# Kernel optimization log

Measured on AMD Instinct MI355X. Metric: run time of the kernel, lower is better.

## Reference

```python
"""Hybrid post-norm decoder trunk: DEPTH layers, each a single parallel-branch token-mixing sub-layer.

Each layer applies one combined input projection to the residual stream h (B, S, D_MODEL). Its columns
feed four causal token mixers, each of width MIX_WIDTH with its own SiLU gate path:
  A: differential attention, with a T5 relative-position bias table shared by all layers
  B: HGRN2 chunkwise gated linear recurrence with state expansion and a per-layer forget lower bound
  C: RWKV-7 time mixing: token shift, LoRA decay, value residual, delta-rule vector state
  D: stick-breaking attention, strictly causal, no positional encoding
Each branch is projected up to D_MODEL and the branches are merged by per-channel sigmoid gates
computed from h. One output projection follows, then the DeepNorm residual
h <- LayerNorm(alpha * h + out).
Input x: (BATCH, SEQ, D_MODEL) float32. Output: (BATCH, SEQ, D_MODEL).
"""
import math
import jax, jax.numpy as jnp
from jax import lax
import numpy as np

D_MODEL = 2048
BATCH = 4
SEQ = 4096
DEPTH = 4

MIX_WIDTH = D_MODEL // 2
N_BRANCH = 4
Q_BLOCK = 128
DA_QK_DIM = 64
DA_V_DIM = 2 * DA_QK_DIM
DA_HEADS = MIX_WIDTH // DA_V_DIM
HG_DK = 128
HG_DV = 128
HG_HEADS = MIX_WIDTH // HG_DK
HG_CHUNK = 64
RW_HEAD = 64
RW_HEADS = MIX_WIDTH // RW_HEAD
RW_W_RANK = 64
RW_A_RANK = 64
RW_V_RANK = 32
RW_LN_EPS = 64e-5
SB_DIM = 128
SB_HEADS = MIX_WIDTH // SB_DIM
REL_BUCKETS = 32
REL_MAX_DIST = 128
LN_EPS = 1e-5
RMS_EPS = 1e-6
DEEPNORM_ALPHA = (2 * DEPTH) ** 0.25
DEEPNORM_BETA = (8 * DEPTH) ** -0.25

RW_MIX = 3 * MIX_WIDTH + RW_W_RANK + RW_A_RANK
COL_SIZES = (
    DA_HEADS * 2 * DA_QK_DIM, DA_HEADS * 2 * DA_QK_DIM, DA_HEADS * DA_V_DIM, MIX_WIDTH,
    HG_HEADS * HG_DK, HG_HEADS * HG_DK, HG_HEADS * HG_DV, MIX_WIDTH,
    RW_MIX, MIX_WIDTH,
    SB_HEADS * SB_DIM, SB_HEADS * SB_DIM, SB_HEADS * SB_DIM, MIX_WIDTH,
    N_BRANCH * D_MODEL,
)
IN_COLS = sum(COL_SIZES)
SPLIT_POINTS = tuple(int(c) for c in np.cumsum(COL_SIZES)[:-1])
RW_SPLITS = (MIX_WIDTH, 2 * MIX_WIDTH, 3 * MIX_WIDTH, 3 * MIX_WIDTH + RW_W_RANK)
MERGE_SPLITS = tuple(D_MODEL * i for i in range(1, N_BRANCH))


def layer_norm(x, g, b, eps=LN_EPS):
    xf = x.astype(jnp.float32)
    mu = jnp.mean(xf, -1, keepdims=True)
    var = jnp.mean(jnp.square(xf - mu), -1, keepdims=True)
    return ((xf - mu) * lax.rsqrt(var + eps) * g + b).astype(x.dtype)


def rms_norm(x, g, eps=RMS_EPS):
    xf = x.astype(jnp.float32)
    return (xf * lax.rsqrt(jnp.mean(xf * xf, -1, keepdims=True) + eps) * g).astype(x.dtype)


def token_shift(z):
    return jnp.pad(z[:, :-1], ((0, 0), (1, 0), (0, 0)))


def t5_bucket(dist):
    max_exact = REL_BUCKETS // 2
    n = jnp.maximum(dist, 0)
    nf = jnp.maximum(n, 1).astype(jnp.float32)
    large = max_exact + (jnp.log(nf / max_exact) / math.log(REL_MAX_DIST / max_exact)
                         * (REL_BUCKETS - max_exact)).astype(jnp.int32)
    large = jnp.minimum(large, REL_BUCKETS - 1)
    return jnp.where(n < max_exact, n, large)


def diff_attention(q, k, v, rel_table, lam, subln_g, layer):
    B, S, H, _, Dk = q.shape
    Dv = v.shape[-1]
    lam_init = 0.8 - 0.6 * math.exp(-0.3 * layer)
    lamf = lam.astype(jnp.float32)
    lam_full = jnp.exp(jnp.sum(lamf[0] * lamf[1])) - jnp.exp(jnp.sum(lamf[2] * lamf[3])) + lam_init
    nb = S // Q_BLOCK
    qb = q.reshape(B, nb, Q_BLOCK, H, 2, Dk).transpose(1, 0, 2, 3, 4, 5)
    kpos = jnp.arange(S)
    scale = Dk ** -0.5

    def block(args):
        qi, bi = args
        qpos = bi * Q_BLOCK + jnp.arange(Q_BLOCK)
        dist = qpos[:, None] - kpos[None, :]
        bias = rel_table[t5_bucket(dist)].astype(jnp.float32).transpose(2, 0, 1)
        s = jnp.einsum('bqhmd,bkhmd->bhmqk', qi, k).astype(jnp.float32) * scale + bias[None, :, None]
        s = jnp.where((dist >= 0)[None, None, None], s, -jnp.inf)
        p = jax.nn.softmax(s, axis=-1)
        a = p[:, :, 0] - lam_full * p[:, :, 1]
        return jnp.einsum('bhqk,bkhd->bqhd', a.astype(v.dtype), v)

    o = lax.map(block, (qb, jnp.arange(nb)))
    o = o.transpose(1, 0, 2, 3, 4).reshape(B, S, H, Dv)
    o = rms_norm(o, subln_g) * (1.0 - lam_init)
    return o.reshape(B, S, H * Dv)


def hgrn2_chunked(q, log_f, k, i):
    B, S, H, Dk = q.shape
    Dv = i.shape[-1]
    nc = S // HG_CHUNK
    f32 = jnp.float32

    def to_chunks(t):
        return t.astype(f32).reshape(B, nc, HG_CHUNK, H, t.shape[-1]).transpose(1, 0, 3, 2, 4)

    causal = jnp.tril(jnp.ones((HG_CHUNK, HG_CHUNK), dtype=bool))[:, :, None]

    def step(state, xs):
        qc, lfc, kc, ic = xs
        b = jnp.cumsum(lfc, axis=2)
        inter = jnp.einsum('bhcd,bhde->bhce', qc * jnp.exp(b), state)
        diff = b[:, :, :, None, :] - b[:, :, None, :, :]
        decay = jnp.exp(jnp.where(causal, diff, -jnp.inf))
        scores = jnp.sum(qc[:, :, :, None, :] * decay * kc[:, :, None, :, :], axis=-1)
        intra = jnp.einsum('bhts,bhse->bhte', scores, ic)
        b_last = b[:, :, -1:, :]
        state = (jnp.exp(b_last[:, :, 0, :])[..., None] * state
                 + jnp.einsum('bhsd,bhse->bhde', kc * jnp.exp(b_last - b), ic))
        return state, inter + intra

    state0 = jnp.zeros((B, H, Dk, Dv), f32)
    _, o = lax.scan(step, state0, (to_chunks(q), to_chunks(log_f), to_chunks(k), to_chunks(i)))
    return o.transpose(1, 0, 3, 2, 4).reshape(B, S, H, Dv)


def rwkv7_scan(r, w, k, v, a, b):
    B, S, H, N = r.shape

    def step(state, xs):
        rt, wt, kt, vt, at, bt = xs
        sa = jnp.einsum('bhvk,bhk->bhv', state, at)
        state = state * wt[:, :, None, :] + sa[..., None] * bt[:, :, None, :] + vt[..., None] * kt[:, :, None, :]
        return state, jnp.einsum('bhvk,bhk->bhv', state, rt)

    xs = tuple(t.transpose(1, 0, 2, 3) for t in (r, w, k, v, a, b))
    _, o = lax.scan(step, jnp.zeros((B, H, N, N), jnp.float32), xs)
    return o.transpose(1, 0, 2, 3)


def rwkv7_branch(zm, zg, v_gate_logit, v_first, mu, w0, w2, a0, a2, k_k, k_a, r_k, lnx_g, lnx_b):
    B, S, _ = zm.shape
    dt = zm.dtype
    f32 = jnp.float32
    zm = (zm + (token_shift(zm) - zm) * mu).astype(f32)
    r, k, v, wd, ad = jnp.split(zm, RW_SPLITS, axis=-1)
    w_log = -jax.nn.softplus(-(w0 + jnp.tanh(wd) @ w2)) - 0.5
    decay = jnp.exp(-jnp.exp(w_log))
    a = jax.nn.sigmoid(a0 + ad @ a2)
    if v_first is None:
        v_first = v
    else:
        v = v + (v_first - v) * jax.nn.sigmoid(v_gate_logit.astype(f32))

    def hd(t):
        return t.reshape(B, S, RW_HEADS, RW_HEAD)

    kk = hd(k * k_k)
    kk = kk / jnp.maximum(jnp.sqrt(jnp.sum(kk * kk, -1, keepdims=True)), 1e-12)
    k = k * (1.0 + (a - 1.0) * k_a)
    rh, kh, vh, ah = hd(r), hd(k), hd(v), hd(a)
    o = rwkv7_scan(rh, hd(decay), kh, vh, -kk, kk * ah)
    mu_o = jnp.mean(o, -1, keepdims=True)
    var_o = jnp.mean(jnp.square(o - mu_o), -1, keepdims=True)
    g_h = lnx_g.reshape(RW_HEADS, RW_HEAD)
    b_h = lnx_b.reshape(RW_HEADS, RW_HEAD)
    o = (o - mu_o) * lax.rsqrt(var_o + RW_LN_EPS) * g_h + b_h
    o = o + jnp.sum(rh * kh * r_k, -1, keepdims=True) * vh
    y = o.reshape(B, S, MIX_WIDTH).astype(dt) * jax.nn.silu(zg)
    return y, v_first


def stick_breaking_attention(q, k, v):
    B, S, H, D = q.shape
    nb = S // Q_BLOCK
    qb = q.reshape(B, nb, Q_BLOCK, H, D).transpose(1, 0, 2, 3, 4)
    kpos = jnp.arange(S)
    scale = D ** -0.5

    def block(args):
        qi, bi = args
        qpos = bi * Q_BLOCK + jnp.arange(Q_BLOCK)
        strict = (qpos[:, None] > kpos[None, :])[None, None]
        z = jnp.einsum('bqhd,bkhd->bhqk', qi, k).astype(jnp.float32) * scale
        log_beta = jax.nn.log_sigmoid(z)
        log_keep = jnp.where(strict, jax.nn.log_sigmoid(-z), 0.0)
        between = lax.cumsum(log_keep, axis=3, reverse=True) - log_keep
        wgt = jnp.where(strict, jnp.exp(log_beta + between), 0.0)
        return jnp.einsum('bhqk,bkhd->bqhd', wgt.astype(v.dtype), v)

    o = lax.map(block, (qb, jnp.arange(nb)))
    return o.transpose(1, 0, 2, 3, 4).reshape(B, S, H * D)


def setup_inputs(seed: int = 0) -> dict:
    key = jax.random.key(seed)
    ks = jax.random.split(key, 32)
    nrm = jax.random.normal
    f32 = jnp.float32
    L1 = DEPTH - 1
    return {
        'x': nrm(ks[0], (BATCH, SEQ, D_MODEL), f32),
        'w_in': nrm(ks[1], (DEPTH, D_MODEL, IN_COLS), f32) * D_MODEL ** -0.5,
        'rel_bias': nrm(ks[2], (REL_BUCKETS, DA_HEADS), f32) * 0.5,
        'da_lambda': nrm(ks[3], (DEPTH, 4, DA_QK_DIM), f32) * 0.1,
        'da_subln': 1.0 + 0.02 * nrm(ks[4], (DEPTH, DA_V_DIM), f32),
        'hg_lower': nrm(ks[5], (DEPTH, HG_HEADS * HG_DK), f32) * 0.5,
        'hg_norm': 1.0 + 0.02 * nrm(ks[6], (DEPTH, HG_DV), f32),
        'rw_mu': jax.random.uniform(ks[7], (DEPTH, RW_MIX), f32),
        'rw_w0': jax.random.uniform(ks[8], (DEPTH, MIX_WIDTH), f32, -6.0, -1.0),
        'rw_w2': nrm(ks[9], (DEPTH, RW_W_RANK, MIX_WIDTH), f32) * 0.1 * RW_W_RANK ** -0.5,
        'rw_a0': nrm(ks[10], (DEPTH, MIX_WIDTH), f32) * 0.1,
        'rw_a2': nrm(ks[11], (DEPTH, RW_A_RANK, MIX_WIDTH), f32) * 0.5 * RW_A_RANK ** -0.5,
        'rw_v1': nrm(ks[12], (L1, D_MODEL, RW_V_RANK), f32) * D_MODEL ** -0.5,
        'rw_v_mu': jax.random.uniform(ks[13], (L1, RW_V_RANK), f32),
        'rw_v0': 1.0 + 0.1 * nrm(ks[14], (L1, MIX_WIDTH), f32),
        'rw_v2': nrm(ks[15], (L1, RW_V_RANK, MIX_WIDTH), f32) * 0.5 * RW_V_RANK ** -0.5,
        'rw_kk': 0.85 + 0.05 * nrm(ks[16], (DEPTH, MIX_WIDTH), f32),
        'rw_ka': 1.0 + 0.05 * nrm(ks[17], (DEPTH, MIX_WIDTH), f32),
        'rw_rk': nrm(ks[18], (DEPTH, RW_HEADS, RW_HEAD), f32) * 0.1,
        'rw_lnx_g': 1.0 + 0.02 * nrm(ks[19], (DEPTH, MIX_WIDTH), f32),
        'rw_lnx_b': 0.02 * nrm(ks[20], (DEPTH, MIX_WIDTH), f32),
        'w_branch': nrm(ks[21], (DEPTH, N_BRANCH, MIX_WIDTH, D_MODEL), f32) * MIX_WIDTH ** -0.5,
        'w_out': nrm(ks[22], (DEPTH, D_MODEL, D_MODEL), f32) * D_MODEL ** -0.5 * DEEPNORM_BETA,
        'ln_g': 1.0 + 0.02 * nrm(ks[23], (DEPTH, D_MODEL), f32),
        'ln_b': 0.02 * nrm(ks[24], (DEPTH, D_MODEL), f32),
    }


def reference(x, w_in, rel_bias, da_lambda, da_subln, hg_lower, hg_norm, rw_mu, rw_w0, rw_w2, rw_a0,
              rw_a2, rw_v1, rw_v_mu, rw_v0, rw_v2, rw_kk, rw_ka, rw_rk, rw_lnx_g, rw_lnx_b,
              w_branch, w_out, ln_g, ln_b):
    B, S, _ = x.shape
    f32 = jnp.float32
    lbs = jnp.cumsum(jax.nn.softmax(hg_lower.astype(f32), axis=0), axis=0)
    lbs = lbs - lbs[0:1]
    h = x
    v_first = None
    for l in range(DEPTH):
        z = h @ w_in[l]
        (a_q, a_k, a_v, a_g, h_q, h_f, h_i, h_g, r_mix, r_g,
         s_q, s_k, s_v, s_g, m_g) = jnp.split(z, SPLIT_POINTS, axis=-1)

        y_a = diff_attention(a_q.reshape(B, S, DA_HEADS, 2, DA_QK_DIM), a_k.reshape(B, S, DA_HEADS, 2, DA_QK_DIM),
                             a_v.reshape(B, S, DA_HEADS, DA_V_DIM), rel_bias, da_lambda[l], da_subln[l], l)
        y_a = y_a * jax.nn.silu(a_g)

        lb = lbs[l]
        zf = h_f.astype(f32)
        log_f = jnp.logaddexp(jnp.log(lb), jnp.log1p(-lb) + jax.nn.log_sigmoid(zf))
        k_in = (1.0 - lb) * jax.nn.sigmoid(-zf)
        o_h = hgrn2_chunked(h_q.reshape(B, S, HG_HEADS, HG_DK), log_f.reshape(B, S, HG_HEADS, HG_DK),
                            k_in.reshape(B, S, HG_HEADS, HG_DK), h_i.reshape(B, S, HG_HEADS, HG_DV))
        y_b = rms_norm(o_h, hg_norm[l]).reshape(B, S, MIX_WIDTH).astype(h.dtype) * jax.nn.silu(h_g)

        if l == 0:
            v_gate_logit = None
        else:
            vd = h @ rw_v1[l - 1]
            vd = vd + (token_shift(vd) - vd) * rw_v_mu[l - 1]
            v_gate_logit = rw_v0[l - 1] + vd @ rw_v2[l - 1]
        y_c, v_first = rwkv7_branch(r_mix, r_g, v_gate_logit, v_first, rw_mu[l], rw_w0[l], rw_w2[l], rw_a0[l],
                                    rw_a2[l], rw_kk[l], rw_ka[l], rw_rk[l], rw_lnx_g[l], rw_lnx_b[l])

        y_d = stick_breaking_attention(s_q.reshape(B, S, SB_HEADS, SB_DIM), s_k.reshape(B, S, SB_HEADS, SB_DIM),
                                       s_v.reshape(B, S, SB_HEADS, SB_DIM)) * jax.nn.silu(s_g)

        gates = jnp.split(m_g, MERGE_SPLITS, axis=-1)
        branches = (y_a, y_b, y_c, y_d)
        merged = jax.nn.sigmoid(gates[0]) * (branches[0] @ w_branch[l, 0])
        for n in range(1, N_BRANCH):
            merged = merged + jax.nn.sigmoid(gates[n]) * (branches[n] @ w_branch[l, n])
        out = merged @ w_out[l]
        h = layer_norm(DEEPNORM_ALPHA * h + out, ln_g[l], ln_b[l])
    return h
```

## Files before the change

kernel.hip:

```cpp
#ifdef EMU
#include "emu.h"
#else
#include <hip/hip_runtime.h>
#include <cstdio>
#include <cstdint>
#endif

#ifndef CFG_D_MODEL
#define CFG_D_MODEL 2048
#endif
#ifndef CFG_BATCH
#define CFG_BATCH 4
#endif
#ifndef CFG_SEQ
#define CFG_SEQ 4096
#endif
#ifndef CFG_DEPTH
#define CFG_DEPTH 4
#endif
constexpr int D = CFG_D_MODEL, NB = CFG_BATCH, S = CFG_SEQ, L = CFG_DEPTH, MIX = D / 2, M = NB * S;
constexpr int AH = MIX / 128, HH = MIX / 128, RH = MIX / 64, SH = MIX / 128;
constexpr int RW_MIX = 3 * MIX + 128;
constexpr int C_AQ = 0, C_AK = MIX, C_AV = 2 * MIX, C_AG = 3 * MIX, C_HQ = 4 * MIX, C_HF = 5 * MIX, C_HI = 6 * MIX, C_HG = 7 * MIX;
constexpr int C_RM = 8 * MIX, C_RG = C_RM + RW_MIX, C_SQ = C_RG + MIX, C_SK = C_SQ + MIX, C_SV = C_SK + MIX, C_SG = C_SV + MIX, C_MG = C_SG + MIX;
constexpr int IN_COLS = C_MG + 4 * D;
constexpr int C_VD = C_MG, CG0 = ((C_MG + 32 + 255) / 256) * 256, NP = CG0 + 4 * D, ZLD = CG0;
constexpr float LN_EPS = 1e-5f, RMS_EPS = 1e-6f, RW_LN_EPS = 64e-5f;
constexpr float LOG2E = 1.4426950408889634f, LN2 = 0.6931471805599453f;

constexpr size_t al256(size_t x) { return (x + 255) & ~(size_t)255; }
constexpr size_t WS_CTL = 0, CTL_BYTES = 1u << 20;
constexpr size_t SM_LAM = CTL_BYTES;
constexpr size_t SM_LB = SM_LAM + 256;
constexpr size_t SM_BT = al256(SM_LB + (size_t)3 * L * MIX * 4);
constexpr size_t SM_W2T = al256(SM_BT + (size_t)AH * 132 * 4);
constexpr size_t SM_A2T = al256(SM_W2T + (size_t)L * MIX * 64 * 2);
constexpr size_t SM_V2T = al256(SM_A2T + (size_t)L * MIX * 64 * 2);
constexpr size_t WS_WIN = al256(SM_V2T + (size_t)L * MIX * 32 * 2);
constexpr size_t WS_WBR = al256(WS_WIN + (size_t)L * NP * D * 2);
constexpr size_t WS_WOUT = al256(WS_WBR + (size_t)L * D * 4 * MIX * 2);
constexpr size_t WS_XN = al256(WS_WOUT + (size_t)L * D * D * 2);
constexpr size_t WS_H = al256(WS_XN + (size_t)M * D * 2);
constexpr size_t WS_Z = al256(WS_H + (size_t)M * D * 4);
constexpr size_t WS_Y = al256(WS_Z + (size_t)M * ZLD * 2);
constexpr size_t WS_RHO = al256(WS_Y + (size_t)M * 4 * MIX * 2);
constexpr size_t WS_P = al256(WS_RHO + (size_t)M * 4 * D * 2);
constexpr size_t WS_MG = al256(WS_P + (size_t)M * 4 * D * 2);
constexpr size_t WS_OUTF = al256(WS_MG + (size_t)M * D * 2);
constexpr size_t WS_VF = al256(WS_OUTF + (size_t)M * D * 4);
constexpr size_t WS_SCI = al256(WS_VF + (size_t)M * MIX * 4);
constexpr size_t WS_SCO = al256(WS_SCI + (size_t)M * MIX * 6 * 4);
constexpr size_t WS_BON = al256(WS_SCO + (size_t)M * MIX * 4);
constexpr size_t HG_CHUNKS = (size_t)NB * (MIX / 128) * (S / 64);
constexpr size_t WS_HGQF = al256(WS_BON + (size_t)M * RH * 4);
constexpr size_t WS_HGIN = al256(WS_HGQF + HG_CHUNKS * 16 * 64 * 16);
constexpr size_t WS_HGDS = al256(WS_HGIN + HG_CHUNKS * 8 * 4 * 64 * 16);
constexpr size_t WS_HGVE = al256(WS_HGDS + HG_CHUNKS * 8 * 8 * 64 * 16);
constexpr size_t WS_HGSF = al256(WS_HGVE + HG_CHUNKS * 256 * 4);
constexpr int FX_T = 4, FX_ROWS = NB * FX_T;
constexpr size_t WS_ZF = al256(WS_HGSF + HG_CHUNKS * 8 * 4 * 64 * 16);
constexpr size_t WS_OEX = al256(WS_ZF + (size_t)FX_ROWS * ZLD * 4);
constexpr size_t WS_OEXC = al256(WS_OEX + (size_t)NB * (MIX / 128) * FX_T * 128 * 4);
constexpr size_t WS_END = al256(WS_OEXC + (size_t)NB * FX_T * MIX * 4);
constexpr size_t WS_RC = WS_P;
static_assert((size_t)NB * (MIX / 64) * (S / 16) * 22784 <= WS_VF - WS_P, "RWKV records fit the aliased region");

typedef unsigned short bf16_t;
typedef short bf16x8 __attribute__((ext_vector_type(8)));
typedef short s16x4 __attribute__((ext_vector_type(4)));
typedef float f32x16 __attribute__((ext_vector_type(16)));
typedef float f32x4 __attribute__((ext_vector_type(4)));
typedef float f32x2 __attribute__((ext_vector_type(2)));
typedef unsigned u32x4 __attribute__((ext_vector_type(4)));
typedef unsigned u32x2 __attribute__((ext_vector_type(2)));
#ifdef EMU
#define DI static inline
#define DM inline
#define LAS
#define GAS
#define WAVE_SYNC() emu_wave_barrier()
#define MFMA32(a, b, c) emu_mfma32(a, b, c)
#define MFMA16(a, b, c) emu_mfma16(a, b, c)
#define TR_READ(p) emu_tr_read((const void*)(p))
#define ROW_ROR(x, n) emu_row_ror(x, n)
#define ANY(p) emu_any(p)
#define RFL(x) (x)
DI float ex2(float x) { return exp2f(x); }
DI float lg2(float x) { return log2f(x); }
DI float frcp(float x) { return 1.f / x; }
DI float frsq(float x) { return 1.f / sqrtf(x); }
DI float u2f(unsigned u) { float f; memcpy(&f, &u, 4); return f; }
DI unsigned f2u(float f) { unsigned u; memcpy(&u, &f, 4); return u; }
#else
#define DI __device__ __forceinline__
#define DM __device__ __forceinline__
#define LAS __attribute__((address_space(3)))
#define GAS __attribute__((address_space(1)))
#define WAVE_SYNC() do { __builtin_amdgcn_fence(__ATOMIC_RELEASE, "wavefront"); __builtin_amdgcn_wave_barrier(); __builtin_amdgcn_fence(__ATOMIC_ACQUIRE, "wavefront"); } while (0)
#define MFMA32(a, b, c) __builtin_amdgcn_mfma_f32_32x32x16_bf16((a), (b), (c), 0, 0, 0)
#define MFMA16(a, b, c) __builtin_amdgcn_mfma_f32_16x16x32_bf16((a), (b), (c), 0, 0, 0)
typedef short v4i16_t __attribute__((ext_vector_type(4)));
#define TR_READ(p) __builtin_bit_cast(s16x4, __builtin_amdgcn_ds_read_tr16_b64_v4i16((LAS v4i16_t*)(p)))
#define ROW_ROR(x, n) __builtin_bit_cast(float, __builtin_amdgcn_update_dpp(0, __builtin_bit_cast(int, (x)), 0x120 + (n), 0xf, 0xf, false))
#define ANY(p) __any(p)
#define RFL(x) __builtin_amdgcn_readfirstlane(x)
DI float ex2(float x) { return __builtin_amdgcn_exp2f(x); }
DI float lg2(float x) { return __builtin_amdgcn_logf(x); }
DI float frcp(float x) { return __builtin_amdgcn_rcpf(x); }
DI float frsq(float x) { return __builtin_amdgcn_rsqf(x); }
DI float u2f(unsigned u) { return __builtin_bit_cast(float, u); }
DI unsigned f2u(float f) { return __builtin_bit_cast(unsigned, f); }
#endif
#ifdef EMU
#define SCHED_FENCE()
#else
#define SCHED_FENCE() __builtin_amdgcn_sched_barrier(0)
#endif
typedef LAS char* lptr;
#ifdef EMU
DI int TID() { return (int)threadIdx.x; }
#else
DI int TID() { int t = (int)threadIdx.x; asm volatile("" : "+v"(t)); return t; }
#endif
DI float bf2f(bf16_t v) { return u2f(((unsigned)v) << 16); }
DI bf16_t f2bf(float f) { unsigned u = f2u(f); return (bf16_t)((u + 0x7fffu + ((u >> 16) & 1u)) >> 16); }
#ifdef EMU
DI unsigned pk2(float lo, float hi) { return (unsigned)f2bf(lo) | ((unsigned)f2bf(hi) << 16); }
#else
typedef __bf16 bf16x2_hw __attribute__((ext_vector_type(2)));
DI unsigned pk2(float lo, float hi) { const f32x2 v = {lo, hi}; return __builtin_bit_cast(unsigned, __builtin_convertvector(v, bf16x2_hw)); }
#endif
DI float bflo(unsigned w) { return u2f(w << 16); }
DI float bfhi(unsigned w) { return u2f(w & 0xffff0000u); }
DI float fexp(float x) { return ex2(x * LOG2E); }
DI float flog(float x) { return lg2(x) * LN2; }
DI float fsigmoid(float x) { return frcp(1.f + fexp(-x)); }
DI float fsilu(float x) { return x * fsigmoid(x); }
DI float fsoftplus(float x) { return fmaxf(x, 0.f) + flog(1.f + fexp(-fabsf(x))); }
DI int crow(int i, int h) { return (i & 3) + 8 * (i >> 2) + 4 * h; }
DI bf16x8 pack8(float a0, float a1, float a2, float a3, float a4, float a5, float a6, float a7) {
    u32x4 w; w.x = pk2(a0, a1); w.y = pk2(a2, a3); w.z = pk2(a4, a5); w.w = pk2(a6, a7); return __builtin_bit_cast(bf16x8, w);
}
DI bf16x8 cat4(s16x4 lo, s16x4 hi) { return __builtin_shufflevector(lo, hi, 0, 1, 2, 3, 4, 5, 6, 7); }

struct Params {
    const float* in[25];
    float* out;
    unsigned char* ws;
};
#ifdef EMU
typedef const Params* KP;
#else
typedef const __attribute__((address_space(4))) Params* KP;
#endif
enum { I_X = 0, I_WIN, I_REL, I_LAM, I_SUBLN, I_HGLOW, I_HGNORM, I_MU, I_W0, I_W2, I_A0, I_A2, I_V1, I_VMU, I_V0, I_V2, I_KK, I_KA, I_RK, I_LNXG, I_LNXB, I_WBR, I_WOUT, I_LNG, I_LNB };
namespace pg8 {
#ifdef EMU
#define PG8_LAS
#else
#define PG8_LAS __attribute__((address_space(3)))
#endif
typedef unsigned short bf16_t;
typedef short bf16x8 __attribute__((ext_vector_type(8)));
typedef float f32x4 __attribute__((ext_vector_type(4)));
typedef unsigned u32x4 __attribute__((ext_vector_type(4)));
constexpr int BM = 256, BK = 64, HALF = 128, HTB = HALF * BK * 2  , STAGE_BYTES = 8 * HTB, NXCD = 8, WGM = 8;

__host__ __device__ __forceinline__ int lds_byte(int r, int c) { const int st = (r >> 4) * 2 + (c >> 5), rr = r & 15, cc = c & 31, ob = rr * 64 + cc * 2; return st * 1024 + (ob ^ (((ob >> 9) & 1) << 5)); }
__host__ __device__ __forceinline__ void stage_rc(int b, int& R, int& C) { const int st = b / 1024, sb = b % 1024, swz = sb ^ (((sb >> 9) & 1) << 5); R = (st >> 1) * 16 + swz / 64; C = (st & 1) * 32 + (swz % 64) / 2; }
__host__ __device__ __forceinline__ int perm32(int rho) { const int n = rho >> 4, i = rho & 15; return 8 * (i >> 2) + 4 * n + (i & 3); }

struct Unit { int pm, pn, ka; };
struct Gemm { const bf16_t* A; const bf16_t* Bt; int M, N, K, lda, ldb; };

struct StaticOrder {
    int nM, nN, nwg, G, c;
    __host__ __device__ void init(int M, int N, int G_, int c_) { nM = M / BM; nN = N / BM; nwg = nM * nN; G = G_; c = c_; }
    __host__ __device__ bool next(int i, Unit& u) const {
        const long L = (long)i * G + c; if (L >= nwg) return false;
        int wgid = (int)L; { const int q = nwg / NXCD, r = nwg % NXCD, xcd = wgid % NXCD, off = wgid / NXCD; wgid = (xcd < r ? xcd * (q + 1) : r * (q + 1) + (xcd - r) * q) + off; }
        const int nig = WGM * nN, gid = wgid / nig, fm = gid * WGM, gsz = (nM - fm) < WGM ? (nM - fm) : WGM;
        u.pm = fm + ((wgid % nig) % gsz); u.pn = (wgid % nig) / gsz; u.ka = 0; return true;
    }
    __device__ __forceinline__ void a_ready(const Unit&) const {}
    __device__ __forceinline__ void done(const Unit&) const {}
};
#ifndef EMU
template <class Epi, class Sched, bool ALIGN_EPI, bool SP2, int LDA, int LDB, int KDIM>
__device__ __forceinline__ void gemm_phase(PG8_LAS unsigned char* lds, const Gemm g, const Sched& S, const Epi& E) {
    const int tid = TID(), wid = __builtin_amdgcn_readfirstlane(tid >> 6), lane = tid & 63, wr = wid >> 2, wc = wid & 3, fr = lane & 15, fq = lane >> 4;
    constexpr int K = KDIM, nt = K / BK;
    unsigned voffA, voffB;
    { int R, C; stage_rc(tid * 16, R, C); const int Rb = Epi::PERM ? ((R & ~31) + perm32(R & 31)) : R;
      voffA = (unsigned)(R * LDA + C) * 2u; voffB = (unsigned)(Rb * LDB + C) * 2u; }
    const size_t qA = (size_t)64 * LDA * 2, qB = (size_t)64 * LDB * 2;
    const size_t kstep = (size_t)(BK * 2);
    const size_t hstepA = (size_t)HALF * LDA * 2, hstepB = (size_t)HALF * LDB * 2;
    const size_t tstepA = 2 * hstepA, tstepB = 2 * hstepB;
    const unsigned ldsw = (unsigned)wid * 1024u;
    const int aoff = lds_byte(wr * 64 + fr, fq * 8), boff = lds_byte(wc * 32 + fr, fq * 8);
#define PG8_SA(b, h) (((b) * 2 + (h)) * HTB)
#define PG8_SB(b, h) ((4 + (b) * 2 + (h)) * HTB)
#define PG8_STAGE_X(bufoff, gbase, voff, q) do { _Pragma("unroll") for (int _i = 0; _i < 2; ++_i) \
        __builtin_amdgcn_global_load_lds((const unsigned*)((const char*)(gbase) + (size_t)_i * (q) + (voff)), (PG8_LAS unsigned*)(lds + (bufoff) + ldsw + _i * 8192), 16, 0, 0); } while (0)
#define PG8_STAGE_A(bufoff, gbase) PG8_STAGE_X(bufoff, gbase, voffA, qA)
#define PG8_STAGE_B(bufoff, gbase) PG8_STAGE_X(bufoff, gbase, voffB, qB)
#define PG8_LDA(dst, b, h) do { _Pragma("unroll") for (int m = 0; m < 4; ++m) _Pragma("unroll") for (int k = 0; k < 2; ++k) dst[m][k] = *(const PG8_LAS bf16x8*)(lds + PG8_SA(b, h) + aoff + m * 2048 + k * 1024); } while (0)
#define PG8_LDB(dst, b, h) do { _Pragma("unroll") for (int n = 0; n < 2; ++n) _Pragma("unroll") for (int k = 0; k < 2; ++k) dst[n][k] = *(const PG8_LAS bf16x8*)(lds + PG8_SB(b, h) + boff + n * 2048 + k * 1024); } while (0)
#define PG8_MMA(ai, bj, At, Bt) do { __builtin_amdgcn_s_setprio(1); _Pragma("unroll") for (int m = 0; m < 4; ++m) _Pragma("unroll") for (int n = 0; n < 2; ++n) _Pragma("unroll") for (int k = 0; k < 2; ++k) \
        acc[ai][bj][m][n] = __builtin_amdgcn_mfma_f32_16x16x32_bf16(Bt[n][k], At[m][k], acc[ai][bj][m][n], 0, 0, 0); __builtin_amdgcn_s_setprio(0); } while (0)
#define PG8_WAIT_V(n) asm volatile("s_waitcnt vmcnt(" #n ")" ::: "memory")
#define PG8_WAIT_L(n) asm volatile("s_waitcnt lgkmcnt(" #n ")" ::: "memory")
#define PG8_BAR __builtin_amdgcn_s_barrier()
#define PG8_SCHED __builtin_amdgcn_sched_barrier(0)
    Unit cur, nxt; int ui = 0;
    if (!S.next(0, cur)) return;
    f32x4 acc[2][2][4][2];
#pragma unroll
    for (int a = 0; a < 2; ++a)
#pragma unroll
        for (int b = 0; b < 2; ++b)
#pragma unroll
            for (int m = 0; m < 4; ++m)
#pragma unroll
                for (int n = 0; n < 2; ++n) acc[a][b][m][n] = (f32x4){0.f, 0.f, 0.f, 0.f};
    bf16x8 At[4][2], B0[2][2], B1[2][2];
    const char* cA = (const char*)g.A + (size_t)cur.pm * tstepA + (size_t)cur.ka * 2; const char* cB = (const char*)g.Bt + (size_t)cur.pn * tstepB;
    S.a_ready(cur);
    if constexpr (SP2) {
        PG8_STAGE_B(PG8_SB(0, 0), cB); PG8_STAGE_B(PG8_SB(0, 1), cB + hstepB); PG8_STAGE_A(PG8_SA(0, 0), cA); PG8_STAGE_A(PG8_SA(0, 1), cA + hstepA);
        if (wr == 1) PG8_BAR;
        PG8_WAIT_V(2); PG8_BAR;
        PG8_STAGE_B(PG8_SB(1, 0), cB + kstep); PG8_STAGE_A(PG8_SA(1, 0), cA + kstep); PG8_STAGE_B(PG8_SB(1, 1), cB + hstepB + kstep);
        PG8_WAIT_V(6); PG8_BAR;
    } else {
        PG8_STAGE_B(PG8_SB(0, 0), cB); PG8_STAGE_A(PG8_SA(0, 0), cA); PG8_STAGE_B(PG8_SB(0, 1), cB + hstepB); PG8_STAGE_A(PG8_SA(0, 1), cA + hstepA);
        if (wr == 1) PG8_BAR;
        PG8_WAIT_V(4); PG8_BAR;
        PG8_STAGE_B(PG8_SB(1, 0), cB + kstep); PG8_STAGE_A(PG8_SA(1, 0), cA + kstep); PG8_STAGE_B(PG8_SB(1, 1), cB + hstepB + kstep);
        PG8_WAIT_V(6); PG8_BAR;
    }
    for (;;) {
        const bool has_next = S.next(ui + 1, nxt);
        const char* nA = has_next ? (const char*)g.A + (size_t)nxt.pm * tstepA + (size_t)nxt.ka * 2 : cA; const char* nB = has_next ? (const char*)g.Bt + (size_t)nxt.pn * tstepB : cB;
        for (int t = 0; t < nt; t += 2) {
            if constexpr (Epi::MIDK > 0) { if (t > 0 && (t % Epi::MIDK) == 0) E.mid(acc, cur, t / Epi::MIDK - 1, wr, wc, fr, fq); }
            const bool last = (t == nt - 2);
            const char* a1 = cA + (size_t)(t + 1) * kstep;
            const char* a2 = last ? nA : cA + (size_t)(t + 2) * kstep; const char* b2 = last ? nB : cB + (size_t)(t + 2) * kstep;
            const char* a3 = a2 + kstep; const char* b3 = b2 + kstep;
            if (last && has_next) S.a_ready(nxt);
            if constexpr (SP2) {
            PG8_LDB(B0, 0, 0); PG8_LDB(B1, 0, 1); PG8_SCHED; PG8_LDA(At, 0, 0); PG8_STAGE_A(PG8_SA(1, 1), a1 + hstepA);
            PG8_WAIT_V(8); PG8_WAIT_L(0); PG8_BAR; PG8_MMA(0, 0, At, B0); PG8_MMA(0, 1, At, B1); PG8_BAR; PG8_SCHED;
            PG8_LDA(At, 0, 1); PG8_STAGE_B(PG8_SB(0, 0), b2); PG8_STAGE_B(PG8_SB(0, 1), b2 + hstepB); PG8_STAGE_A(PG8_SA(0, 0), a2);
            PG8_WAIT_V(8); PG8_WAIT_L(0); PG8_BAR; PG8_MMA(1, 0, At, B0); PG8_MMA(1, 1, At, B1); PG8_BAR; PG8_SCHED;
            PG8_LDB(B0, 1, 0); PG8_LDB(B1, 1, 1); PG8_SCHED; PG8_LDA(At, 1, 0); PG8_STAGE_A(PG8_SA(0, 1), a2 + hstepA);
            PG8_WAIT_V(8); PG8_WAIT_L(0); PG8_BAR; PG8_MMA(0, 0, At, B0); PG8_MMA(0, 1, At, B1); PG8_BAR; PG8_SCHED;
            PG8_LDA(At, 1, 1); PG8_STAGE_B(PG8_SB(1, 0), b3); PG8_STAGE_B(PG8_SB(1, 1), b3 + hstepB); PG8_STAGE_A(PG8_SA(1, 0), a3);
            PG8_WAIT_V(8); PG8_WAIT_L(0); PG8_BAR; PG8_MMA(1, 0, At, B0); PG8_MMA(1, 1, At, B1); PG8_BAR; PG8_SCHED;
            } else {
            PG8_LDB(B0, 0, 0); PG8_SCHED; PG8_LDA(At, 0, 0); PG8_STAGE_A(PG8_SA(1, 1), a1 + hstepA);
            PG8_WAIT_L(8); PG8_BAR; PG8_WAIT_L(0); PG8_MMA(0, 0, At, B0); PG8_BAR; PG8_SCHED;
            PG8_LDB(B1, 0, 1); PG8_STAGE_B(PG8_SB(0, 0), b2);
            PG8_BAR; PG8_WAIT_L(0); PG8_MMA(0, 1, At, B1); PG8_BAR;
            PG8_LDA(At, 0, 1); PG8_STAGE_A(PG8_SA(0, 0), a2);
            PG8_BAR; PG8_WAIT_L(0); PG8_MMA(1, 0, At, B0); PG8_BAR; PG8_SCHED;
            PG8_STAGE_B(PG8_SB(0, 1), b2 + hstepB);
            PG8_WAIT_V(6); PG8_BAR; PG8_MMA(1, 1, At, B1); PG8_BAR;
            PG8_LDB(B0, 1, 0); PG8_SCHED; PG8_LDA(At, 1, 0); PG8_STAGE_A(PG8_SA(0, 1), a2 + hstepA);
            PG8_WAIT_L(8); PG8_BAR; PG8_WAIT_L(0); PG8_MMA(0, 0, At, B0); PG8_BAR; PG8_SCHED;
            PG8_LDB(B1, 1, 1); PG8_STAGE_B(PG8_SB(1, 0), b3);
            PG8_BAR; PG8_WAIT_L(0); PG8_MMA(0, 1, At, B1); PG8_BAR;
            PG8_LDA(At, 1, 1); PG8_STAGE_A(PG8_SA(1, 0), a3);
            PG8_BAR; PG8_WAIT_L(0); PG8_MMA(1, 0, At, B0); PG8_BAR; PG8_SCHED;
            PG8_STAGE_B(PG8_SB(1, 1), b3 + hstepB);
            PG8_WAIT_V(6); PG8_BAR; PG8_MMA(1, 1, At, B1); PG8_BAR;
            }
        }
        if constexpr (ALIGN_EPI) { if (wr == 0) PG8_BAR; }
        if constexpr (!Epi::AFTER_DRAIN) { E(acc, cur, wr, wc, fr, fq); S.done(cur); }
        if (!has_next) break;
#pragma unroll
        for (int a = 0; a < 2; ++a)
#pragma unroll
            for (int b = 0; b < 2; ++b)
#pragma unroll
                for (int m = 0; m < 4; ++m)
#pragma unroll
                    for (int n = 0; n < 2; ++n) acc[a][b][m][n] = (f32x4){0.f, 0.f, 0.f, 0.f};
        cur = nxt; cA = nA; cB = nB; ++ui;
        if constexpr (ALIGN_EPI) { if (wr == 1) PG8_BAR; }
    }
    PG8_WAIT_V(0);
    if constexpr (!ALIGN_EPI) { if (wr == 0) PG8_BAR; }
    PG8_BAR;
    if constexpr (Epi::AFTER_DRAIN) { E.fused(acc, cur, wr, wc, fr, fq, lds, wid, lane); S.done(cur); }
#undef PG8_SA
#undef PG8_SB
#undef PG8_STAGE_X
#undef PG8_STAGE_A
#undef PG8_STAGE_B
#undef PG8_LDA
#undef PG8_LDB
#undef PG8_MMA
#undef PG8_WAIT_V
#undef PG8_WAIT_L
#undef PG8_BAR
#undef PG8_SCHED
}
#endif
}
#ifdef EMU
#define EPI_COORDS()
#else
#define EPI_COORDS() { const int t_ = TID(); const int w_ = RFL(t_ >> 6), l_ = t_ & 63; wr = w_ >> 2; wc = w_ & 3; fr = l_ & 15; fq = l_ >> 4; }
#endif
struct EpiInproj {
    static constexpr bool PERM = true, AFTER_DRAIN = false; static constexpr int MIDK = 0;
    bf16_t* O; int ldc; bf16_t* RHO; int gate_pn0;
    DM void operator()(const f32x4 (&acc)[2][2][4][2], const pg8::Unit& u, int wr, int wc, int fr, int fq) const {
        const int row0 = u.pm * 256 + wr * 64 + fr;
        if (u.pn < gate_pn0) { const int col0 = u.pn * 256 + wc * 32 + 8 * fq;
#pragma unroll
            for (int ai = 0; ai < 2; ++ai)
#pragma unroll
                for (int m = 0; m < 4; ++m) { bf16_t* rowp = O + (size_t)(row0 + ai * 128 + m * 16) * ldc + col0;
#pragma unroll
                    for (int bj = 0; bj < 2; ++bj) { const f32x4 v0 = acc[ai][bj][m][0], v1 = acc[ai][bj][m][1];
                        u32x4 w; w.x = pk2(v0[0], v0[1]); w.y = pk2(v0[2], v0[3]); w.z = pk2(v1[0], v1[1]); w.w = pk2(v1[2], v1[3]);
                        *(u32x4*)(rowp + bj * 128) = w; } }
        } else {
            const int T = u.pn - gate_pn0, pnc = T >> 2, bjc = (T & 3) >> 1, wcc = 2 * (T & 1) + (wc >> 1), fqc = fq, nc = wc & 1;
            bf16_t* base = RHO + ((((size_t)u.pm * (D / 256) + pnc) * 4) * 8 + (wr * 4 + wcc)) * (size_t)(16 * 64 * 8) + bjc * 512 + (fqc * 16 + fr) * 8 + nc * 4;
            constexpr size_t SEG_STRIDE = (size_t)8 * 16 * 64 * 8;
#pragma unroll
            for (int ai = 0; ai < 2; ++ai)
#pragma unroll
                for (int m = 0; m < 4; ++m) { bf16_t* rp = base + (ai * 4 + m) * 1024; float r0[4], r1[4], r2[4], r3[4];
#pragma unroll
                    for (int e = 0; e < 4; ++e) { const float d0 = 1.f + fexp(-acc[ai][0][m][0][e]), d1 = 1.f + fexp(-acc[ai][0][m][1][e]), d2 = 1.f + fexp(-acc[ai][1][m][0][e]), d3 = 1.f + fexp(-acc[ai][1][m][1][e]);
                        const float i0 = frcp(d0), i1 = frcp(d1), i2 = frcp(d2), i3 = frcp(d3);
                        r0[e] = i0; r1[e] = i1; r2[e] = i2; r3[e] = i3; }
                    u32x2 w; w.x = pk2(r0[0], r0[1]); w.y = pk2(r0[2], r0[3]); *(u32x2*)(rp) = w; w.x = pk2(r1[0], r1[1]); w.y = pk2(r1[2], r1[3]); *(u32x2*)(rp + SEG_STRIDE) = w;
                    w.x = pk2(r2[0], r2[1]); w.y = pk2(r2[2], r2[3]); *(u32x2*)(rp + 2 * SEG_STRIDE) = w; w.x = pk2(r3[0], r3[1]); w.y = pk2(r3[2], r3[3]); *(u32x2*)(rp + 3 * SEG_STRIDE) = w; } }
    }
};
struct EpiGateP {
    static constexpr bool PERM = false, AFTER_DRAIN = false; static constexpr int MIDK = 0;
    bf16_t* O; int ldc; const bf16_t* SG;
    DM void operator()(const f32x4 (&acc)[2][2][4][2], const pg8::Unit& u, int wr, int wc, int fr, int fq) const {
        const int n = u.pn / (D / 256), pnc = u.pn % (D / 256);
        const u32x4* base = (const u32x4*)(SG + ((((size_t)u.pm * (D / 256) + pnc) * 4 + n) * 8 + (wr * 4 + wc)) * (size_t)(16 * 64 * 8)) + (fq * 16 + fr);
        const int row0 = u.pm * 256 + wr * 64 + fr, col0 = u.pn * 256 + wc * 32 + 4 * fq;
#pragma unroll
        for (int ai = 0; ai < 2; ++ai)
#pragma unroll
            for (int m = 0; m < 4; ++m) { bf16_t* rowp = O + (size_t)(row0 + ai * 128 + m * 16) * ldc + col0;
#pragma unroll
                for (int bj = 0; bj < 2; ++bj) { const u32x4 g = base[((ai * 4 + m) * 2 + bj) * 64]; const f32x4 v0 = acc[ai][bj][m][0], v1 = acc[ai][bj][m][1];
                    u32x2 w0, w1; w0.x = pk2(v0[0] * bflo(g.x), v0[1] * bfhi(g.x)); w0.y = pk2(v0[2] * bflo(g.y), v0[3] * bfhi(g.y)); w1.x = pk2(v1[0] * bflo(g.z), v1[1] * bfhi(g.z)); w1.y = pk2(v1[2] * bflo(g.w), v1[3] * bfhi(g.w));
                    *(u32x2*)(rowp + bj * 128) = w0; *(u32x2*)(rowp + bj * 128 + 16) = w1; } }
    }
};
struct EpiF32 {
    static constexpr bool PERM = false, AFTER_DRAIN = false; static constexpr int MIDK = 0;
    float* O; int ldc;
    DM void operator()(const f32x4 (&acc)[2][2][4][2], const pg8::Unit& u, int wr, int wc, int fr, int fq) const {
        const int row0 = u.pm * 256 + wr * 64 + fr, col0 = u.pn * 256 + wc * 32 + 4 * fq;
#pragma unroll
        for (int ai = 0; ai < 2; ++ai)
#pragma unroll
            for (int m = 0; m < 4; ++m) { float* rowp = O + (size_t)(row0 + ai * 128 + m * 16) * ldc + col0;
#pragma unroll
                for (int bj = 0; bj < 2; ++bj)
#pragma unroll
                    for (int n = 0; n < 2; ++n) *(f32x4*)(rowp + bj * 128 + n * 16) = acc[ai][bj][m][n]; }
    }
};

#ifdef EMU
template <class Epi> static void emu_gemm(const pg8::Gemm g, const Epi& E, int ka_div = 0, int ka_mul = 0) {
    if (g.M % 256 || g.N % 256) { printf("emu_gemm: M %d N %d not multiples of 256\n", g.M, g.N); exit(1); }
    std::vector<float> C((size_t)256 * 256);
    const int seglen = (Epi::MIDK > 0) ? Epi::MIDK * 64 : g.K, nseg = g.K / seglen;
    for (int pm = 0; pm < g.M / 256; ++pm) for (int pn = 0; pn < g.N / 256; ++pn) {
        pg8::Unit u{pm, pn, 0};
        std::fill(C.begin(), C.end(), 0.f);
        for (int sg = 0; sg < nseg; ++sg) {
            for (int i = 0; i < 256; ++i) for (int j = 0; j < 256; ++j) { float a = 0.f; const bf16_t* ar = g.A + (size_t)(pm * 256 + i) * g.lda + sg * seglen + (ka_div ? (pn / ka_div) * ka_mul : 0); const bf16_t* br = g.Bt + (size_t)(pn * 256 + j) * g.ldb + sg * seglen;
                for (int k = 0; k < seglen; ++k) a += bf2f(ar[k]) * bf2f(br[k]); C[(size_t)i * 256 + j] += a; }
            const bool fin = (sg == nseg - 1);
            for (int wid = 0; wid < 8; ++wid) for (int lane = 0; lane < 64; ++lane) { const int wr = wid >> 2, wc = wid & 3, fr = lane & 15, fq = lane >> 4;
                f32x4 acc[2][2][4][2];
                for (int ai = 0; ai < 2; ++ai) for (int bj = 0; bj < 2; ++bj) for (int m = 0; m < 4; ++m) for (int n = 0; n < 2; ++n) for (int e = 0; e < 4; ++e) {
                    const int r = 128 * ai + 64 * wr + 16 * m + fr; const int c = Epi::PERM ? (128 * bj + 32 * wc + 8 * fq + 4 * n + e) : (128 * bj + 32 * wc + 16 * n + 4 * fq + e);
                    acc[ai][bj][m][n][e] = C[(size_t)r * 256 + c]; }
                if (fin) E(acc, u, wr, wc, fr, fq);
                else { if constexpr (Epi::MIDK > 0) E.mid(acc, u, sg, wr, wc, fr, fq);
                    for (int ai = 0; ai < 2; ++ai) for (int bj = 0; bj < 2; ++bj) for (int m = 0; m < 4; ++m) for (int n = 0; n < 2; ++n) for (int e = 0; e < 4; ++e) {
                        const int r = 128 * ai + 64 * wr + 16 * m + fr; const int c = Epi::PERM ? (128 * bj + 32 * wc + 8 * fq + 4 * n + e) : (128 * bj + 32 * wc + 16 * n + 4 * fq + e);
                        C[(size_t)r * 256 + c] = acc[ai][bj][m][n][e]; } } }
        }
    }
}
#endif
DI int gate_row(int sc) { const int n = sc / D, j = sc % D, jl = j & 63; return CG0 + 256 * (j >> 6) + 128 * (n >> 1) + 32 * (jl >> 4) + 8 * ((jl >> 2) & 3) + 4 * (n & 1) + (jl & 3); }
template <bool GATE> DI void transpose_item(const float* W, int N, bf16_t* dst, size_t ld_dst, int row_off, int col_off, LAS float* scr, int kb, int nb, int lane) {
    const int k0 = 64 * kb, n0 = 32 * nb;
#pragma unroll 8
    for (int i = 0; i < 32; ++i) { const int kk = 2 * i + (lane >> 5); scr[kk * 33 + (lane & 31)] = W[(size_t)(k0 + kk) * N + n0 + (lane & 31)]; }
    WAVE_SYNC();
    const int c = lane & 7;
#pragma unroll
    for (int j = 0; j < 4; ++j) { const int n = (lane >> 3) + 8 * j; const LAS float* s = scr + (8 * c) * 33 + n;
        u32x4 o; o.x = pk2(s[0 * 33], s[1 * 33]); o.y = pk2(s[2 * 33], s[3 * 33]); o.z = pk2(s[4 * 33], s[5 * 33]); o.w = pk2(s[6 * 33], s[7 * 33]);
        const int drow = GATE ? gate_row(n0 + n - C_MG) : (row_off + n0 + n);
        *(u32x4*)(dst + (size_t)drow * ld_dst + col_off + k0 + 8 * c) = o; }
    WAVE_SYNC();
}
__device__ const unsigned char T5_THR[15] = {19, 21, 24, 27, 31, 35, 40, 46, 52, 59, 67, 77, 87, 99, 113};
DI int t5_bucket(int n) { if (n < 16) return n; int b = 16;
#pragma unroll
    for (int i = 0; i < 15; ++i) b += (n >= (int)T5_THR[i]) ? 1 : 0;
    return b; }

DI void phase_prologue(KP p, lptr lds) {
    const int tid = TID(), lane = tid & 63, wave = tid >> 6;
    const int gw = blockIdx.x * 8 + wave, NGW = gridDim.x * 8;
    const size_t gt = (size_t)blockIdx.x * 512 + tid, NGT = (size_t)gridDim.x * 512;
    LAS float* scr = (LAS float*)(lds + wave * 8704);
    bf16_t* WIN = (bf16_t*)(p->ws + WS_WIN); bf16_t* WBR = (bf16_t*)(p->ws + WS_WBR); bf16_t* WOUT = (bf16_t*)(p->ws + WS_WOUT);
    constexpr int NI_IN = (D / 64) * (IN_COLS / 32), NI_V1 = (D / 64) * 1, NI_BR = (MIX / 64) * (D / 32), NI_OUT = (D / 64) * (D / 32);
    constexpr int PER_L = NI_IN + NI_V1 + 4 * NI_BR + NI_OUT;
    for (int it = gw; it < L * PER_L; it += NGW) {
        const int l = it / PER_L; int r = it % PER_L;
        if (r < NI_IN) { const int nblk = IN_COLS / 32, nb = r % nblk; const float* src = p->in[I_WIN] + (size_t)l * D * IN_COLS; bf16_t* dstw = WIN + (size_t)l * NP * D;
            if (32 * nb >= C_MG) transpose_item<true>(src, IN_COLS, dstw, D, 0, 0, scr, r / nblk, nb, lane); else transpose_item<false>(src, IN_COLS, dstw, D, 0, 0, scr, r / nblk, nb, lane); continue; } r -= NI_IN;
        if (r < NI_V1) { if (l > 0) transpose_item<false>(p->in[I_V1] + (size_t)(l - 1) * D * 32, 32, WIN + (size_t)l * NP * D, D, C_VD, 0, scr, r, 0, lane); continue; } r -= NI_V1;
        if (r < 4 * NI_BR) { const int n = r / NI_BR, rr = r % NI_BR, nblk = D / 32;
            transpose_item<false>(p->in[I_WBR] + ((size_t)l * 4 + n) * MIX * D, D, WBR + (size_t)l * 4 * D * MIX, MIX, n * D, 0, scr, rr / nblk, rr % nblk, lane); continue; } r -= 4 * NI_BR;
        { const int nblk = D / 32; transpose_item<false>(p->in[I_WOUT] + (size_t)l * D * D, D, WOUT + (size_t)l * D * D, D, 0, 0, scr, r / nblk, r % nblk, lane); }
    }
    for (int l = 0; l < L; ++l) { const int r0 = (l == 0) ? C_VD : C_VD + 32; const size_t n8 = (size_t)(CG0 - r0) * D / 8; u32x4* dst = (u32x4*)(WIN + ((size_t)l * NP + r0) * D);
        for (size_t i = gt; i < n8; i += NGT) dst[i] = (u32x4){0u, 0u, 0u, 0u}; }
    { const f32x4* x4 = (const f32x4*)p->in[I_X]; u32x2* xn = (u32x2*)(p->ws + WS_XN);
      for (size_t i = gt; i < (size_t)M * D / 4; i += NGT) { const f32x4 v = x4[i]; u32x2 o; o.x = pk2(v[0], v[1]); o.y = pk2(v[2], v[3]); xn[i] = o; } }
    { bf16_t* W2T = (bf16_t*)(p->ws + SM_W2T); bf16_t* A2T = (bf16_t*)(p->ws + SM_A2T); bf16_t* V2T = (bf16_t*)(p->ws + SM_V2T);
      for (size_t i = gt; i < (size_t)L * MIX * 64; i += NGT) { const int j = (int)(i % 64); const int c = (int)((i / 64) % MIX); const int l = (int)(i / ((size_t)64 * MIX));
          W2T[i] = f2bf(p->in[I_W2][((size_t)l * 64 + j) * MIX + c]); A2T[i] = f2bf(p->in[I_A2][((size_t)l * 64 + j) * MIX + c]); }
      for (size_t i = gt; i < (size_t)L * MIX * 32; i += NGT) { const int j = (int)(i % 32); const int c = (int)((i / 32) % MIX); const int l = (int)(i / ((size_t)32 * MIX));
          V2T[i] = (l > 0) ? f2bf(p->in[I_V2][((size_t)(l - 1) * 32 + j) * MIX + c]) : (bf16_t)0; } }
    if (blockIdx.x == 0) {
        float* LAM = (float*)(p->ws + SM_LAM); float* LB = (float*)(p->ws + SM_LB); float* BT = (float*)(p->ws + SM_BT);
        if (tid < L) { const float* lm = p->in[I_LAM] + (size_t)tid * 256; float s1 = 0.f, s2 = 0.f;
            for (int i = 0; i < 64; ++i) { s1 += lm[i] * lm[64 + i]; s2 += lm[128 + i] * lm[192 + i]; }
            const float li = 0.8f - 0.6f * expf(-0.3f * (float)tid); LAM[tid] = expf(s1) - expf(s2) + li; LAM[L + tid] = li; }
        for (int c = tid; c < MIX; c += 512) { float mx = -1e30f; for (int l = 0; l < L; ++l) mx = fmaxf(mx, p->in[I_HGLOW][(size_t)l * MIX + c]);
            float den = 0.f; for (int l = 0; l < L; ++l) den += expf(p->in[I_HGLOW][(size_t)l * MIX + c] - mx);
            float cum = 0.f; for (int l = 0; l < L; ++l) { if (l > 0) cum += expf(p->in[I_HGLOW][(size_t)l * MIX + c] - mx) / den;
                LB[(size_t)l * MIX + c] = cum; LB[(size_t)(L + l) * MIX + c] = (l > 0) ? logf(cum) : -1e30f; LB[(size_t)(2 * L + l) * MIX + c] = log1pf(-cum); } }
        for (int i = tid; i < AH * 132; i += 512) { const int h = i / 132, d = i % 132; const int bk = (d >= 128) ? 31 : t5_bucket(d); BT[i] = p->in[I_REL][bk * AH + h] * LOG2E; }
    }
}
constexpr int ATT_KSTR = 272, ATT_VSTR = 320;
constexpr int ATT_K_OFF = 0, ATT_V_OFF = 64 * ATT_KSTR, ATT_BUF = ATT_V_OFF + 64 * ATT_VSTR, ATT_BT_OFF = 2 * ATT_BUF, ATT_X_OFF = 0;
struct KVRegs { u32x4 k[2], v[2]; };
DI void load_kv(KVRegs& rg, const bf16_t* Z, size_t row0, int kcol, int vcol, int tid) {
#pragma unroll
    for (int i = 0; i < 2; ++i) { const int pc = tid + 512 * i, row = pc >> 4, c16 = pc & 15;
        rg.k[i] = *(const u32x4*)(Z + (row0 + row) * ZLD + kcol + c16 * 8);
        rg.v[i] = *(const u32x4*)(Z + (row0 + row) * ZLD + vcol + c16 * 8); }
}
DI void store_kv(const KVRegs& rg, lptr lds, int tid) {
#pragma unroll
    for (int i = 0; i < 2; ++i) { const int pc = tid + 512 * i, row = pc >> 4, c16 = pc & 15;
        *(LAS u32x4*)(lds + ATT_K_OFF + row * ATT_KSTR + c16 * 16) = rg.k[i];
        *(LAS u32x4*)(lds + ATT_V_OFF + row * ATT_VSTR + c16 * 16) = rg.v[i]; }
}
DI void pv_acc(f32x16 (&o)[4], const f32x16& pt, lptr lds, int kh, int lane) {
    const int hh = lane >> 5, gsub = (lane >> 4) & 1, i16 = lane & 15, qq = i16 >> 2, pp = i16 & 3;
#pragma unroll
    for (int s = 0; s < 2; ++s) {
        const bf16x8 pb = pack8(pt[8 * s], pt[8 * s + 1], pt[8 * s + 2], pt[8 * s + 3], pt[8 * s + 4], pt[8 * s + 5], pt[8 * s + 6], pt[8 * s + 7]);
        const lptr vrow = lds + ATT_V_OFF + (32 * kh + 16 * s + 4 * hh + qq) * ATT_VSTR + gsub * 32 + pp * 8;
#pragma unroll
        for (int db = 0; db < 4; ++db) {
            const s16x4 lo = TR_READ(vrow + db * 64), hi = TR_READ(vrow + 8 * ATT_VSTR + db * 64);
            o[db] = MFMA32(cat4(lo, hi), pb, o[db]); }
    }
}
DI void phase_att_a(KP p, int layer, lptr lds, int unit) {
    const int tid = TID(), lane = tid & 63, wid = RFL(tid >> 6), r = lane & 31, hh = lane >> 5;
    constexpr int NQB = S / 128;
    const int qb = NQB - 1 - (unit / (NB * AH)), bh = unit % (NB * AH), h = bh % AH, b = bh / AH;
    const int mp = wid & 1, qs = wid >> 1, q0 = qb * 128, qw0 = q0 + 32 * qs, q = qw0 + r;
    const bf16_t* Z = (const bf16_t*)(p->ws + WS_Z); const size_t rowb = (size_t)b * S;
    const float* LAM = (const float*)(p->ws + SM_LAM); const float lam_full = LAM[layer], lam_init = LAM[L + layer];
    LAS float* BT = (LAS float*)(lds + ATT_BT_OFF);
    __syncthreads();
    if (tid < 132) BT[tid] = ((const float*)(p->ws + SM_BT))[h * 132 + tid];
    bf16x8 qf[4];
    { const bf16_t* qp = Z + (rowb + q) * ZLD + C_AQ + h * 128 + mp * 64 + 8 * hh; const float qsc = 0.125f * LOG2E;
#pragma unroll
      for (int ds = 0; ds < 4; ++ds) { const u32x4 w = *(const u32x4*)(qp + 16 * ds);
          qf[ds] = pack8(bflo(w.x) * qsc, bfhi(w.x) * qsc, bflo(w.y) * qsc, bfhi(w.y) * qsc, bflo(w.z) * qsc, bfhi(w.z) * qsc, bflo(w.w) * qsc, bfhi(w.w) * qsc); } }
    f32x16 o[4];
#pragma unroll
    for (int db = 0; db < 4; ++db)
#pragma unroll
        for (int i = 0; i < 16; ++i) o[db][i] = 0.f;
    float mrun = -INFINITY, lrun = 0.f;
    const int nkt = (q0 + 128) / 64;
    KVRegs rg; load_kv(rg, Z, rowb, C_AK + h * 128, C_AV + h * 128, tid);
    store_kv(rg, lds, tid);
    if (nkt > 1) load_kv(rg, Z, rowb + 64, C_AK + h * 128, C_AV + h * 128, tid);
    __syncthreads();
    for (int kt = 0; kt < nkt; ++kt) {
        const int k0 = kt * 64; const lptr buf = lds + (kt & 1) * ATT_BUF;
        if (kt + 1 < nkt) store_kv(rg, lds + ((kt + 1) & 1) * ATT_BUF, tid);
        if (kt + 2 < nkt) load_kv(rg, Z, rowb + k0 + 128, C_AK + h * 128, C_AV + h * 128, tid);
        if (k0 <= qw0 + 31) {
            const bool two = (k0 + 32 <= qw0 + 31);
            const bool far = (qw0 - (k0 + 63) >= 128);
            const float cinit = far ? BT[128] : 0.f;
            f32x16 sc0, sc1;
#pragma unroll
            for (int i = 0; i < 16; ++i) { sc0[i] = cinit; sc1[i] = cinit; }
#pragma unroll
            for (int ds = 0; ds < 4; ++ds) { sc0 = MFMA32(*(const LAS bf16x8*)(buf + ATT_K_OFF + r * ATT_KSTR + mp * 128 + ds * 32 + hh * 16), qf[ds], sc0);
                if (two) sc1 = MFMA32(*(const LAS bf16x8*)(buf + ATT_K_OFF + (32 + r) * ATT_KSTR + mp * 128 + ds * 32 + hh * 16), qf[ds], sc1); }
            if (!far) {
#pragma unroll
                for (int i = 0; i < 16; ++i) { const int d0 = q - (k0 + crow(i, hh)), d1 = d0 - 32; const int i0 = d0 < 0 ? 0 : (d0 > 128 ? 128 : d0), i1 = d1 < 0 ? 0 : (d1 > 128 ? 128 : d1);
                    sc0[i] = (d0 < 0) ? -INFINITY : sc0[i] + BT[i0]; sc1[i] = (d1 < 0 || !two) ? -INFINITY : sc1[i] + BT[i1]; }
            }
            float mx = fmaxf(sc0[0], sc1[0]);
#pragma unroll
            for (int i = 1; i < 16; ++i) mx = fmaxf(mx, fmaxf(sc0[i], sc1[i]));
            mx = fmaxf(mx, __shfl_xor(mx, 32));
            const float mnew = fmaxf(mrun, mx), alpha = ex2(mrun - mnew);
            float sum = 0.f;
#pragma unroll
            for (int i = 0; i < 16; ++i) { const float e0 = ex2(sc0[i] - mnew), e1 = ex2(sc1[i] - mnew); sc0[i] = e0; sc1[i] = e1; sum += e0 + e1; }
            sum += __shfl_xor(sum, 32);
            lrun = lrun * alpha + sum; mrun = mnew;
            if (ANY(alpha != 1.f)) {
#pragma unroll
                for (int db = 0; db < 4; ++db)
#pragma unroll
                    for (int i = 0; i < 16; ++i) o[db][i] *= alpha; }
            pv_acc(o, sc0, buf, 0, lane); if (two) pv_acc(o, sc1, buf, 1, lane);
        }
        __syncthreads();
    }
    __syncthreads();
    const float inv = 1.f / lrun;
    LAS float* X = (LAS float*)(lds + ATT_X_OFF) + (qs * 32 + r) * 132;
    if (mp == 1) {
#pragma unroll
        for (int db = 0; db < 4; ++db)
#pragma unroll
            for (int g = 0; g < 4; ++g) { f32x4 v; v[0] = o[db][4 * g] * inv * lam_full; v[1] = o[db][4 * g + 1] * inv * lam_full; v[2] = o[db][4 * g + 2] * inv * lam_full; v[3] = o[db][4 * g + 3] * inv * lam_full;
                *(LAS f32x4*)(X + 32 * db + 8 * g + 4 * hh) = v; }
    }
    __syncthreads();
    if (mp == 0) {
        float ss = 0.f;
#pragma unroll
        for (int db = 0; db < 4; ++db)
#pragma unroll
            for (int g = 0; g < 4; ++g) { const f32x4 x1 = *(const LAS f32x4*)(X + 32 * db + 8 * g + 4 * hh);
#pragma unroll
                for (int e = 0; e < 4; ++e) { const float x = o[db][4 * g + e] * inv - x1[e]; o[db][4 * g + e] = x; ss += x * x; } }
        ss += __shfl_xor(ss, 32);
        const float rinv = frsq(ss * (1.f / 128.f) + RMS_EPS) * (1.f - lam_init);
        const float* sg = p->in[I_SUBLN] + (size_t)layer * 128;
        const bf16_t* gp = Z + (rowb + q) * ZLD + C_AG + h * 128; bf16_t* yp = (bf16_t*)(p->ws + WS_Y) + (rowb + q) * (4 * MIX) + 0 * MIX + h * 128;
#pragma unroll
        for (int db = 0; db < 4; ++db)
#pragma unroll
            for (int g = 0; g < 4; ++g) { const int d = 32 * db + 8 * g + 4 * hh; const u32x2 gw = *(const u32x2*)(gp + d); const f32x4 sv = *(const f32x4*)(sg + d);
                u32x2 w; w.x = pk2(o[db][4 * g] * rinv * sv[0] * fsilu(bflo(gw.x)), o[db][4 * g + 1] * rinv * sv[1] * fsilu(bfhi(gw.x)));
                w.y = pk2(o[db][4 * g + 2] * rinv * sv[2] * fsilu(bflo(gw.y)), o[db][4 * g + 3] * rinv * sv[3] * fsilu(bfhi(gw.y)));
                *(u32x2*)(yp + d) = w; }
    }
}

constexpr float SB_CUT = -110.f;
DI void phase_att_d(KP p, int layer, lptr lds, int unit) {
    const int tid = TID(), lane = tid & 63, wid = RFL(tid >> 6), r = lane & 31, hh = lane >> 5;
    constexpr int NQB = S / 256;
    const int qb = NQB - 1 - (unit / (NB * SH)), bh = unit % (NB * SH), h = bh % SH, b = bh / SH;
    const int q0 = qb * 256, qw0 = q0 + 32 * wid, q = qw0 + r;
    const bf16_t* Z = (const bf16_t*)(p->ws + WS_Z); const size_t rowb = (size_t)b * S;
    LAS int* FLG = (LAS int*)(lds + ATT_BT_OFF);
    bf16x8 qf[8];
    { const bf16_t* qp = Z + (rowb + q) * ZLD + C_SQ + h * 128 + 8 * hh; const float qsc = 0.08838834764831845f;
#pragma unroll
      for (int ds = 0; ds < 8; ++ds) { const u32x4 w = *(const u32x4*)(qp + 16 * ds);
          qf[ds] = pack8(bflo(w.x) * qsc, bfhi(w.x) * qsc, bflo(w.y) * qsc, bfhi(w.y) * qsc, bflo(w.z) * qsc, bfhi(w.z) * qsc, bflo(w.w) * qsc, bfhi(w.w) * qsc); } }
    f32x16 o[4];
#pragma unroll
    for (int db = 0; db < 4; ++db)
#pragma unroll
        for (int i = 0; i < 16; ++i) o[db][i] = 0.f;
    float carry = 0.f;
    const int kt_hi = (q0 + 255) / 64;
    __syncthreads();
    KVRegs rg; load_kv(rg, Z, rowb + (size_t)kt_hi * 64, C_SK + h * 128, C_SV + h * 128, tid);
    store_kv(rg, lds + (kt_hi & 1) * ATT_BUF, tid);
    if (kt_hi > 0) load_kv(rg, Z, rowb + (size_t)(kt_hi - 1) * 64, C_SK + h * 128, C_SV + h * 128, tid);
    __syncthreads();
    for (int kt = kt_hi; kt >= 0; --kt) {
        const int k0 = kt * 64; const lptr buf = lds + (kt & 1) * ATT_BUF;
        if (kt > 0) store_kv(rg, lds + ((kt - 1) & 1) * ATT_BUF, tid);
        if (kt > 1) load_kv(rg, Z, rowb + k0 - 128, C_SK + h * 128, C_SV + h * 128, tid);
        if (k0 < qw0 + 31) {
#pragma unroll 1
            for (int kh = 1; kh >= 0; --kh) {
                if (k0 + 32 * kh >= qw0 + 31) continue;
                f32x16 z;
#pragma unroll
                for (int i = 0; i < 16; ++i) z[i] = 0.f;
#pragma unroll
                for (int ds = 0; ds < 8; ++ds) { const bf16x8 a = *(const LAS bf16x8*)(buf + ATT_K_OFF + (32 * kh + r) * ATT_KSTR + ds * 32 + hh * 16); z = MFMA32(a, qf[ds], z); }
                f32x16 lk; float gsum[4];
#pragma unroll
                for (int g = 0; g < 4; ++g) { gsum[g] = 0.f;
#pragma unroll
                    for (int e = 0; e < 4; ++e) { const int i = 4 * g + e; const bool valid = (k0 + 32 * kh + crow(i, hh)) < q; const float sp = fsoftplus(z[i]);
                        lk[i] = valid ? -sp : 0.f; z[i] = valid ? (z[i] - sp) : -INFINITY; gsum[g] += lk[i]; } }
                float og[4];
#pragma unroll
                for (int g = 0; g < 4; ++g) og[g] = __shfl_xor(gsum[g], 32);
                float suf[4]; float run = 0.f;
#pragma unroll
                for (int g = 3; g >= 0; --g) {
                    if (hh == 1) { suf[g] = run; run += gsum[g] + og[g]; }
                    else { suf[g] = run + og[g]; run += gsum[g] + og[g]; }
                }
#pragma unroll
                for (int g = 0; g < 4; ++g) { float inner = 0.f;
#pragma unroll
                    for (int e = 3; e >= 0; --e) { const int i = 4 * g + e; const float between = carry + suf[g] + inner; inner += lk[i]; z[i] = ex2((z[i] + between) * LOG2E); } }
                carry += run;
                pv_acc(o, z, buf, kh, lane);
            }
        }
        const int active = ANY(carry > SB_CUT) ? 1 : 0;
        if (lane == 0) FLG[(kt & 1) * 8 + wid] = active;
        __syncthreads();
        int anyact = 0;
#pragma unroll
        for (int w = 0; w < 8; ++w) anyact |= FLG[(kt & 1) * 8 + w];
        if (!anyact) break;
    }
    const bf16_t* gp = Z + (rowb + q) * ZLD + C_SG + h * 128; bf16_t* yp = (bf16_t*)(p->ws + WS_Y) + (rowb + q) * (4 * MIX) + 3 * MIX + h * 128;
#pragma unroll
    for (int db = 0; db < 4; ++db)
#pragma unroll
        for (int g = 0; g < 4; ++g) { const int d = 32 * db + 8 * g + 4 * hh; const u32x2 gw = *(const u32x2*)(gp + d);
            u32x2 w; w.x = pk2(o[db][4 * g] * fsilu(bflo(gw.x)), o[db][4 * g + 1] * fsilu(bfhi(gw.x)));
            w.y = pk2(o[db][4 * g + 2] * fsilu(bflo(gw.y)), o[db][4 * g + 3] * fsilu(bfhi(gw.y)));
            *(u32x2*)(yp + d) = w; }
}
constexpr int HG_STR = 144;
constexpr int HG_QT = 0, HG_KT = 128 * HG_STR, HG_IT = 2 * 128 * HG_STR, HG_SC = 3 * 128 * HG_STR, HG_VEC = HG_SC + 64 * HG_STR;
DI bf16x8 hg_trfrag(lptr img, int col0, int dbase, int lane) {
    const int g = lane >> 4, i16 = lane & 15, qq = i16 >> 2, pp = i16 & 3;
    const lptr a = img + (dbase + 4 * g + qq) * HG_STR + (col0 + 4 * pp) * 2;
    return cat4(TR_READ(a), TR_READ(a + 16 * HG_STR));
}
constexpr int HG_NC = S / 64, HG_NCH = NB * HH * HG_NC;
DI void phase_hg_local(KP p, int layer, lptr lds, int unit) {
    const int tid = TID(), lane = tid & 63, wid = RFL(tid >> 6), g = lane >> 4, c16 = lane & 15;
    const int c = unit % HG_NC, bh = unit / HG_NC, h = bh % HH, b = bh / HH;
    const bf16_t* Z = (const bf16_t*)(p->ws + WS_Z); const size_t row0 = (size_t)b * S + (size_t)c * 64;
    const float* LBp = (const float*)(p->ws + SM_LB);
    LAS float* EBD = (LAS float*)(lds + HG_VEC); LAS float* QTOT = EBD + 128;
    const int ch = tid & 127, tq = tid >> 7;
    const float lb = LBp[(size_t)layer * MIX + h * 128 + ch], loglb = LBp[(size_t)(L + layer) * MIX + h * 128 + ch], log1m = LBp[(size_t)(2 * L + layer) * MIX + h * 128 + ch];
    __syncthreads();
    float bl[16], qv[16], kv[16], iv[16];
    { const bf16_t* zp = Z + (row0 + 16 * tq) * ZLD + h * 128 + ch; float run = 0.f;
#pragma unroll
      for (int t = 0; t < 16; ++t) { const float zq = bf2f(zp[(size_t)t * ZLD + C_HQ]), zf = bf2f(zp[(size_t)t * ZLD + C_HF]); iv[t] = bf2f(zp[(size_t)t * ZLD + C_HI]);
          const float ls = -fsoftplus(-zf);
          float lf; if (lb > 0.f) { const float a_ = loglb, b_ = log1m + ls, mx = fmaxf(a_, b_); lf = mx + flog(fexp(a_ - mx) + fexp(b_ - mx)); } else lf = ls;
          run += lf; bl[t] = run; qv[t] = zq; kv[t] = (1.f - lb) * fexp(ls - zf); }
      QTOT[tq * 128 + ch] = run; }
    __syncthreads();
    { const float t0 = QTOT[ch], t1 = QTOT[128 + ch], t2 = QTOT[256 + ch], t3 = QTOT[384 + ch];
      const float pre = (tq > 0 ? t0 : 0.f) + (tq > 1 ? t1 : 0.f) + (tq > 2 ? t2 : 0.f), bref = t0 + t1, blast = bref + t2 + t3;
      unsigned qw[8], kw[8], iw[8];
#pragma unroll
      for (int t = 0; t < 16; t += 2) { const float b0 = pre + bl[t] - bref, b1 = pre + bl[t + 1] - bref;
          qw[t >> 1] = pk2(qv[t] * fexp(b0), qv[t + 1] * fexp(b1)); kw[t >> 1] = pk2(kv[t] * fexp(-b0), kv[t + 1] * fexp(-b1)); iw[t >> 1] = pk2(iv[t], iv[t + 1]); }
      LAS u32x4* dq = (LAS u32x4*)(lds + HG_QT + ch * HG_STR + tq * 32); dq[0] = (u32x4){qw[0], qw[1], qw[2], qw[3]}; dq[1] = (u32x4){qw[4], qw[5], qw[6], qw[7]};
      LAS u32x4* dk = (LAS u32x4*)(lds + HG_KT + ch * HG_STR + tq * 32); dk[0] = (u32x4){kw[0], kw[1], kw[2], kw[3]}; dk[1] = (u32x4){kw[4], kw[5], kw[6], kw[7]};
      LAS u32x4* di = (LAS u32x4*)(lds + HG_IT + ch * HG_STR + tq * 32); di[0] = (u32x4){iw[0], iw[1], iw[2], iw[3]}; di[1] = (u32x4){iw[4], iw[5], iw[6], iw[7]};
      if (tq == 0) { float* VE = (float*)(p->ws + WS_HGVE) + (size_t)unit * 256; VE[ch] = fexp(bref); VE[128 + ch] = fexp(blast); EBD[ch] = fexp(blast - bref); } }
    __syncthreads();
#pragma unroll
    for (int k2 = 0; k2 < 2; ++k2) { const int ti = 2 * wid + k2, tb = ti >> 2, sb = ti & 3;
        f32x4 acc = (f32x4){0.f, 0.f, 0.f, 0.f};
        if (sb <= tb) {
#pragma unroll
            for (int dp = 0; dp < 4; ++dp) acc = MFMA16(hg_trfrag(lds + HG_QT, 16 * tb, 32 * dp, lane), hg_trfrag(lds + HG_KT, 16 * sb, 32 * dp, lane), acc); }
        const int s = 16 * sb + c16;
#pragma unroll
        for (int e = 0; e < 4; ++e) { const int t = 16 * tb + 4 * g + e; *(LAS bf16_t*)(lds + HG_SC + t * HG_STR + s * 2) = f2bf((s <= t) ? acc[e] : 0.f); }
        ((bf16x8*)(p->ws + WS_HGQF))[((size_t)unit * 16 + ti) * 64 + lane] = hg_trfrag(lds + HG_QT, 16 * (ti >> 2), 32 * (ti & 3), lane); }
    __syncthreads();
    bf16x8 ib[2];
#pragma unroll
    for (int ks = 0; ks < 2; ++ks) ib[ks] = *(const LAS bf16x8*)(lds + HG_IT + (16 * wid + c16) * HG_STR + (8 * g + 32 * ks) * 2);
    f32x4* IN = (f32x4*)(p->ws + WS_HGIN) + ((size_t)unit * 8 + wid) * 4 * 64;
#pragma unroll
    for (int tb = 0; tb < 4; ++tb) { f32x4 acc = (f32x4){0.f, 0.f, 0.f, 0.f};
#pragma unroll
        for (int ks = 0; ks < 2; ++ks) acc = MFMA16(*(const LAS bf16x8*)(lds + HG_SC + (16 * tb + c16) * HG_STR + (8 * g + 32 * ks) * 2), ib[ks], acc);
        IN[tb * 64 + lane] = acc; }
    f32x4* DS = (f32x4*)(p->ws + WS_HGDS) + ((size_t)unit * 8 + wid) * 8 * 64;
#pragma unroll
    for (int db = 0; db < 8; ++db) { f32x4 tmp = (f32x4){0.f, 0.f, 0.f, 0.f};
#pragma unroll
        for (int ks = 0; ks < 2; ++ks) tmp = MFMA16(*(const LAS bf16x8*)(lds + HG_KT + (16 * db + c16) * HG_STR + (8 * g + 32 * ks) * 2), ib[ks], tmp);
        const f32x4 ed = *(const LAS f32x4*)(EBD + 16 * db + 4 * g);
        DS[db * 64 + lane] = tmp * ed; }
}
DI void phase_hg_scan(KP p, int unit) {
    const int tid = TID(), lane = tid & 63, wid = RFL(tid >> 6), g = lane >> 4;
    f32x4 st[8];
#pragma unroll
    for (int db = 0; db < 8; ++db) st[db] = (f32x4){0.f, 0.f, 0.f, 0.f};
    const float* VE0 = (const float*)(p->ws + WS_HGVE) + (size_t)unit * HG_NC * 256;
    const f32x4* DS0 = (const f32x4*)(p->ws + WS_HGDS) + ((size_t)unit * HG_NC * 8 + wid) * 8 * 64 + lane;
    bf16x8* SF0 = (bf16x8*)(p->ws + WS_HGSF) + ((size_t)unit * HG_NC * 8 + wid) * 4 * 64 + lane;
    f32x4 ds[8], el[8], er[8];
#pragma unroll
    for (int db = 0; db < 8; ++db) { ds[db] = DS0[db * 64]; el[db] = *(const f32x4*)(VE0 + 128 + 16 * db + 4 * g); er[db] = *(const f32x4*)(VE0 + 16 * db + 4 * g); }
    for (int c = 0; c < HG_NC; ++c) {
        const int cn = (c + 1 < HG_NC) ? c + 1 : c;
        f32x4 dsn[8], eln[8], ern[8];
#pragma unroll
        for (int db = 0; db < 8; ++db) { dsn[db] = DS0[((size_t)cn * 8 * 8 + db) * 64]; eln[db] = *(const f32x4*)(VE0 + (size_t)cn * 256 + 128 + 16 * db + 4 * g); ern[db] = *(const f32x4*)(VE0 + (size_t)cn * 256 + 16 * db + 4 * g); }
#pragma unroll
        for (int dp = 0; dp < 4; ++dp) { const f32x4 a0 = st[2 * dp] * er[2 * dp], a1 = st[2 * dp + 1] * er[2 * dp + 1];
            SF0[((size_t)c * 8 * 4 + dp) * 64] = pack8(a0[0], a0[1], a0[2], a0[3], a1[0], a1[1], a1[2], a1[3]); }
#pragma unroll
        for (int db = 0; db < 8; ++db) { st[db] = el[db] * st[db] + ds[db]; ds[db] = dsn[db]; el[db] = eln[db]; er[db] = ern[db]; }
    }
}
DI void phase_hg_out(KP p, int layer, lptr lds, int unit) {
    const int tid = TID(), lane = tid & 63, wid = RFL(tid >> 6), g = lane >> 4, c16 = lane & 15;
    const int c = unit % HG_NC, bh = unit / HG_NC, h = bh % HH, b = bh / HH;
    const bf16_t* Z = (const bf16_t*)(p->ws + WS_Z); const size_t row0 = (size_t)b * S + (size_t)c * 64;
    LAS float* PS = (LAS float*)(lds + HG_VEC);
    const float gnorm = p->in[I_HGNORM][(size_t)layer * 128 + 16 * wid + c16];
    const bf16x8* QF = (const bf16x8*)(p->ws + WS_HGQF) + (size_t)unit * 16 * 64 + lane;
    const bf16x8* SF = (const bf16x8*)(p->ws + WS_HGSF) + ((size_t)unit * 8 + wid) * 4 * 64 + lane;
    const f32x4* IN = (const f32x4*)(p->ws + WS_HGIN) + ((size_t)unit * 8 + wid) * 4 * 64 + lane;
    bf16x8 sf[4];
#pragma unroll
    for (int dp = 0; dp < 4; ++dp) sf[dp] = SF[dp * 64];
    f32x4 ot[4];
#pragma unroll
    for (int tb = 0; tb < 4; ++tb) { f32x4 acc = IN[tb * 64];
#pragma unroll
        for (int dp = 0; dp < 4; ++dp) acc = MFMA16(QF[(tb * 4 + dp) * 64], sf[dp], acc);
        ot[tb] = acc; }
    if (c == 0 && g == 0) { const float* OEX = (const float*)(p->ws + WS_OEX) + (size_t)bh * FX_T * 128 + 16 * wid + c16;
#pragma unroll
        for (int e = 0; e < FX_T; ++e) ot[0][e] = OEX[e * 128]; }
    __syncthreads();
#pragma unroll
    for (int tb = 0; tb < 4; ++tb)
#pragma unroll
        for (int e = 0; e < 4; ++e) { float v = ot[tb][e] * ot[tb][e]; v += __shfl_xor(v, 1); v += __shfl_xor(v, 2); v += __shfl_xor(v, 4); v += __shfl_xor(v, 8);
            if (c16 == 0) PS[wid * 64 + 16 * tb + 4 * g + e] = v; }
    __syncthreads();
    const int e_col = h * 128 + 16 * wid + c16;
#pragma unroll
    for (int tb = 0; tb < 4; ++tb)
#pragma unroll
        for (int e = 0; e < 4; ++e) { const int t = 16 * tb + 4 * g + e; float ss = 0.f;
#pragma unroll
            for (int w = 0; w < 8; ++w) ss += PS[w * 64 + t];
            const float gate = bf2f(Z[(row0 + t) * ZLD + C_HG + e_col]);
            ((bf16_t*)(p->ws + WS_Y))[(row0 + t) * (4 * MIX) + 1 * MIX + e_col] = f2bf(ot[tb][e] * frsq(ss * (1.f / 128.f) + RMS_EPS) * gnorm * fsilu(gate)); }
}
DI f32x4 lerp4(const bf16_t* zc, const bf16_t* zp, bool hp, const float* mu) {
    const u32x2 c = *(const u32x2*)zc; u32x2 pv = (u32x2){0u, 0u}; if (hp) pv = *(const u32x2*)zp; const f32x4 m4 = *(const f32x4*)mu;
    f32x4 o; const float c0 = bflo(c.x), c1 = bfhi(c.x), c2 = bflo(c.y), c3 = bfhi(c.y);
    o[0] = c0 + (bflo(pv.x) - c0) * m4[0]; o[1] = c1 + (bfhi(pv.x) - c1) * m4[1]; o[2] = c2 + (bflo(pv.y) - c2) * m4[2]; o[3] = c3 + (bfhi(pv.y) - c3) * m4[3]; return o; }
DI void rw_prep_item(KP p, int layer, int item, int lane) {
    const int r = lane & 31, hh = lane >> 5;
    const int hd = item % RH, tt = item / RH;
    const size_t m = (size_t)tt * 32 + r; const int t = (int)(m % S), b = (int)(m / S); const bool hp = t > 0;
    const bf16_t* Z = (const bf16_t*)(p->ws + WS_Z); const bf16_t* zc = Z + m * ZLD; const bf16_t* zp = hp ? zc - ZLD : zc;
    const float* mu = p->in[I_MU] + (size_t)layer * RW_MIX;
    bf16x8 xw[4], xa[4], xv[2];
#pragma unroll
    for (int s = 0; s < 4; ++s) { const int jj = 16 * s + 8 * hh;
        const f32x4 w0v = lerp4(zc + C_RM + 3 * MIX + jj, zp + C_RM + 3 * MIX + jj, hp, mu + 3 * MIX + jj), w1v = lerp4(zc + C_RM + 3 * MIX + jj + 4, zp + C_RM + 3 * MIX + jj + 4, hp, mu + 3 * MIX + jj + 4);
        xw[s] = pack8(tanhf(w0v[0]), tanhf(w0v[1]), tanhf(w0v[2]), tanhf(w0v[3]), tanhf(w1v[0]), tanhf(w1v[1]), tanhf(w1v[2]), tanhf(w1v[3]));
        const f32x4 a0v = lerp4(zc + C_RM + 3 * MIX + 64 + jj, zp + C_RM + 3 * MIX + 64 + jj, hp, mu + 3 * MIX + 64 + jj), a1v = lerp4(zc + C_RM + 3 * MIX + 64 + jj + 4, zp + C_RM + 3 * MIX + 64 + jj + 4, hp, mu + 3 * MIX + 64 + jj + 4);
        xa[s] = pack8(a0v[0], a0v[1], a0v[2], a0v[3], a1v[0], a1v[1], a1v[2], a1v[3]); SCHED_FENCE(); }
    if (layer > 0) { const float* vmu = p->in[I_VMU] + (size_t)(layer - 1) * 32;
#pragma unroll
        for (int s = 0; s < 2; ++s) { const int jj = 16 * s + 8 * hh;
            const f32x4 v0v = lerp4(zc + C_VD + jj, zp + C_VD + jj, hp, vmu + jj), v1v = lerp4(zc + C_VD + jj + 4, zp + C_VD + jj + 4, hp, vmu + jj + 4);
            xv[s] = pack8(v0v[0], v0v[1], v0v[2], v0v[3], v1v[0], v1v[1], v1v[2], v1v[3]); } }
    else { xv[0] = xw[0]; xv[1] = xw[0]; }
    const bf16_t* W2T = (const bf16_t*)(p->ws + SM_W2T) + (size_t)layer * MIX * 64; const bf16_t* A2T = (const bf16_t*)(p->ws + SM_A2T) + (size_t)layer * MIX * 64;
    const bf16_t* V2T = (const bf16_t*)(p->ws + SM_V2T) + (size_t)layer * MIX * 32;
    float* SCI = (float*)(p->ws + WS_SCI) + (((size_t)b * RH + hd) * S + t) * 384;
    float* VF = (float*)(p->ws + WS_VF) + m * MIX;
    const float* w0 = p->in[I_W0] + (size_t)layer * MIX; const float* a0 = p->in[I_A0] + (size_t)layer * MIX; const float* kkp = p->in[I_KK] + (size_t)layer * MIX;
    const float* kap = p->in[I_KA] + (size_t)layer * MIX; const float* rkp = p->in[I_RK] + (size_t)layer * MIX; const float* v0 = p->in[I_V0] + (size_t)(layer > 0 ? layer - 1 : 0) * MIX;
    float ssq = 0.f;
#pragma unroll 1
    for (int cg = 0; cg < 8; ++cg) {
        const int ch = hd * 64 + 32 * (cg >> 2) + 8 * (cg & 3) + 4 * hh;
        const f32x4 k4 = lerp4(zc + C_RM + MIX + ch, zp + C_RM + MIX + ch, hp, mu + MIX + ch), kq = *(const f32x4*)(kkp + ch);
        ssq += (k4[0] * kq[0] * k4[0] * kq[0] + k4[1] * kq[1] * k4[1] * kq[1]) + (k4[2] * kq[2] * k4[2] * kq[2] + k4[3] * kq[3] * k4[3] * kq[3]); }
    ssq += __shfl_xor(ssq, 32);
    const float kinv = 1.f / fmaxf(sqrtf(ssq), 1e-12f);
    float bon = 0.f;
#pragma unroll 1
    for (int cb = 0; cb < 2; ++cb) {
        const int chA = hd * 64 + 32 * cb + r;
        f32x16 lw, la, lv;
#pragma unroll
        for (int i = 0; i < 16; ++i) { lw[i] = 0.f; la[i] = 0.f; lv[i] = 0.f; }
#pragma unroll
        for (int s = 0; s < 4; ++s) { lw = MFMA32(*(const bf16x8*)(W2T + (size_t)chA * 64 + 16 * s + 8 * hh), xw[s], lw);
                                      la = MFMA32(*(const bf16x8*)(A2T + (size_t)chA * 64 + 16 * s + 8 * hh), xa[s], la); }
        if (layer > 0) {
#pragma unroll
            for (int s = 0; s < 2; ++s) lv = MFMA32(*(const bf16x8*)(V2T + (size_t)chA * 32 + 16 * s + 8 * hh), xv[s], lv); }
#pragma unroll
        for (int gq = 0; gq < 4; ++gq) { f32x4 o_w, o_k, o_a, o_b; const int cl = 32 * cb + 8 * gq + 4 * hh, ch = hd * 64 + cl;
            const f32x4 r4 = lerp4(zc + C_RM + ch, zp + C_RM + ch, hp, mu + ch), k4 = lerp4(zc + C_RM + MIX + ch, zp + C_RM + MIX + ch, hp, mu + MIX + ch);
            f32x4 v4 = lerp4(zc + C_RM + 2 * MIX + ch, zp + C_RM + 2 * MIX + ch, hp, mu + 2 * MIX + ch);
            const f32x4 w04 = *(const f32x4*)(w0 + ch), a04 = *(const f32x4*)(a0 + ch), kq = *(const f32x4*)(kkp + ch), ka4 = *(const f32x4*)(kap + ch), rk4 = *(const f32x4*)(rkp + ch);
            if (layer == 0) { if (t >= FX_T) *(f32x4*)(VF + ch) = v4; }
            else { const f32x4 vf = *(const f32x4*)(VF + ch), v04 = *(const f32x4*)(v0 + ch);
#pragma unroll
                for (int e = 0; e < 4; ++e) v4[e] = v4[e] + (vf[e] - v4[e]) * fsigmoid(v04[e] + lv[4 * gq + e]); }
#pragma unroll
            for (int e = 0; e < 4; ++e) { const int i = 4 * gq + e;
                const float wlog = -fsoftplus(-(w04[e] + lw[i])) - 0.5f; o_w[e] = fexp(-fexp(wlog));
                const float a = fsigmoid(a04[e] + la[i]);
                const float kk = k4[e] * kq[e] * kinv; const float k2 = k4[e] * (1.f + (a - 1.f) * ka4[e]);
                bon += r4[e] * k2 * rk4[e];
                o_k[e] = k2; o_a[e] = -kk; o_b[e] = kk * a; }
            if (t >= FX_T) {
            *(f32x4*)(SCI + 0 * 64 + cl) = r4; *(f32x4*)(SCI + 1 * 64 + cl) = o_w; *(f32x4*)(SCI + 2 * 64 + cl) = o_k;
            *(f32x4*)(SCI + 3 * 64 + cl) = v4; *(f32x4*)(SCI + 4 * 64 + cl) = o_a; *(f32x4*)(SCI + 5 * 64 + cl) = o_b; } SCHED_FENCE(); }
    }
    bon += __shfl_xor(bon, 32);
    if (hh == 0 && t >= FX_T) ((float*)(p->ws + WS_BON))[m * RH + hd] = bon;
}
DI void phase_rw_prep(KP p, int layer) {
    const int tid = TID(), lane = tid & 63, wave = tid >> 6;
    constexpr int NITEM = (M / 32) * RH;
    for (int it = blockIdx.x * 8 + wave; it < NITEM; it += gridDim.x * 8) rw_prep_item(p, layer, it, lane);
}

constexpr int RC_GT = 0, RC_SL = 8192, RC_RH = 16384, RC_OL = 18432, RC_GAM = 22528, RC_BYTES = 22784;
constexpr int RC_NSUB = S / 16;
DI bf16x8 frag4_lds(lptr p) { const u32x2 w = *(const LAS u32x2*)p; u32x4 o; o.x = w.x; o.y = w.y; o.z = 0u; o.w = 0u; return __builtin_bit_cast(bf16x8, o); }
DI bf16x8 frag4_acc(const f32x4& x) { u32x4 o; o.x = pk2(x[0], x[1]); o.y = pk2(x[2], x[3]); o.z = 0u; o.w = 0u; return __builtin_bit_cast(bf16x8, o); }
DI void rw_local_item(KP p, lptr wl, int item, int lane) {
    const int j = item % RC_NSUB, bh = item / RC_NSUB, g = lane >> 4, c16 = lane & 15;
    const float* SCI = (const float*)(p->ws + WS_SCI) + ((size_t)bh * S + (size_t)j * 16) * 384;
    unsigned char* rec = p->ws + WS_RC + (size_t)item * RC_BYTES;
    { float at[16], vt[16], bt[16], kt[16]; float lw = 0.f, gp = 1.f;
#pragma unroll
      for (int t = 0; t < 16; ++t) { const float* s = SCI + t * 384 + lane; const float rr = s[0], w = s[64], k = s[128], v = s[192], a = s[256], b = s[320];
          lw += flog(w); const float gt = fexp(lw), gi = fexp(-lw);
          at[t] = a * gp; vt[t] = v; bt[t] = b * gi; kt[t] = k * gi; gp = gt;
          *(LAS bf16_t*)(wl + t * 128 + lane * 2) = f2bf(at[t]); *(LAS bf16_t*)(wl + 2048 + t * 128 + lane * 2) = f2bf(rr * gt);
          *(LAS bf16_t*)(wl + 4096 + t * 128 + lane * 2) = f2bf(bt[t]); *(LAS bf16_t*)(wl + 6144 + t * 128 + lane * 2) = f2bf(kt[t]); }
      ((float*)(rec + RC_GAM))[lane] = gp;
#pragma unroll
      for (int hfl = 0; hfl < 2; ++hfl) { u32x4 w0, w1, w2, w3; const int t0 = 8 * hfl;
          w0.x = pk2(at[t0], at[t0 + 1]); w0.y = pk2(at[t0 + 2], at[t0 + 3]); w0.z = pk2(at[t0 + 4], at[t0 + 5]); w0.w = pk2(at[t0 + 6], at[t0 + 7]);
          w1.x = pk2(vt[t0], vt[t0 + 1]); w1.y = pk2(vt[t0 + 2], vt[t0 + 3]); w1.z = pk2(vt[t0 + 4], vt[t0 + 5]); w1.w = pk2(vt[t0 + 6], vt[t0 + 7]);
          w2.x = pk2(bt[t0] * gp, bt[t0 + 1] * gp); w2.y = pk2(bt[t0 + 2] * gp, bt[t0 + 3] * gp); w2.z = pk2(bt[t0 + 4] * gp, bt[t0 + 5] * gp); w2.w = pk2(bt[t0 + 6] * gp, bt[t0 + 7] * gp);
          w3.x = pk2(kt[t0] * gp, kt[t0 + 1] * gp); w3.y = pk2(kt[t0 + 2] * gp, kt[t0 + 3] * gp); w3.z = pk2(kt[t0 + 4] * gp, kt[t0 + 5] * gp); w3.w = pk2(kt[t0 + 6] * gp, kt[t0 + 7] * gp);
          *(LAS u32x4*)(wl + 8192 + lane * 32 + 16 * hfl) = w0; *(LAS u32x4*)(wl + 10240 + lane * 32 + 16 * hfl) = w1;
          *(LAS u32x4*)(wl + 12288 + lane * 32 + 16 * hfl) = w2; *(LAS u32x4*)(wl + 14336 + lane * 32 + 16 * hfl) = w3; } }
    WAVE_SYNC();
    f32x4 nab = (f32x4){0.f, 0.f, 0.f, 0.f}, nak = nab, mrb = nab, mrk = nab;
#pragma unroll
    for (int ks = 0; ks < 2; ++ks) { const int off = c16 * 128 + (32 * ks + 8 * g) * 2;
        const bf16x8 fa = *(const LAS bf16x8*)(wl + off), fr = *(const LAS bf16x8*)(wl + 2048 + off), fb = *(const LAS bf16x8*)(wl + 4096 + off), fk = *(const LAS bf16x8*)(wl + 6144 + off);
        nab = MFMA16(fa, fb, nab); nak = MFMA16(fa, fk, nak); mrb = MFMA16(fr, fb, mrb); mrk = MFMA16(fr, fk, mrk); }
    f32x4 rt[4];
#pragma unroll
    for (int cb = 0; cb < 4; ++cb)
#pragma unroll
        for (int e = 0; e < 4; ++e) rt[cb][e] = bf2f(*(const LAS bf16_t*)(wl + 2048 + (4 * g + e) * 128 + (16 * cb + c16) * 2));
    WAVE_SYNC();
#pragma unroll
    for (int e = 0; e < 4; ++e) { const int t = 4 * g + e, i = c16;
        *(LAS float*)(wl + (t * 16 + i) * 4) = (i < t) ? nab[e] : 0.f;
        *(LAS bf16_t*)(wl + 1024 + (t * 16 + i) * 2) = f2bf((i < t) ? nak[e] : 0.f);
        *(LAS bf16_t*)(wl + 1536 + (t * 16 + i) * 2) = f2bf((i <= t) ? mrb[e] : 0.f);
        *(LAS bf16_t*)(wl + 2048 + (t * 16 + i) * 2) = f2bf((i <= t) ? mrk[e] : 0.f); }
    WAVE_SYNC();
    { float tr[16];
#pragma unroll
      for (int t = 0; t < 16; ++t) { float acc = (c16 == t) ? 1.f : 0.f;
#pragma unroll
          for (int s = 0; s < t; ++s) acc += *(const LAS float*)(wl + (t * 16 + s) * 4) * tr[s];
          tr[t] = acc; if (g == 0) *(LAS bf16_t*)(wl + 2560 + (t * 16 + c16) * 2) = f2bf(acc); } }
    WAVE_SYNC();
    const bf16x8 tf = frag4_lds(wl + 2560 + c16 * 32 + 8 * g), nakf = frag4_lds(wl + 1024 + c16 * 32 + 8 * g), mrbf = frag4_lds(wl + 1536 + c16 * 32 + 8 * g), mrkf = frag4_lds(wl + 2048 + c16 * 32 + 8 * g);
    const f32x4 z4 = (f32x4){0.f, 0.f, 0.f, 0.f};
    bf16x8 ahf[4], plf[4];
#pragma unroll
    for (int cb = 0; cb < 4; ++cb) { const f32x4 ah = MFMA16(tf, frag4_lds(wl + 8192 + (16 * cb + c16) * 32 + 8 * g), z4); ahf[cb] = frag4_acc(ah);
        const f32x4 rh = MFMA16(mrbf, ahf[cb], rt[cb]);
#pragma unroll
        for (int e = 0; e < 4; ++e) ((bf16_t*)(rec + RC_RH))[(4 * g + e) * 64 + 16 * cb + c16] = f2bf(rh[e]); }
#pragma unroll
    for (int vb = 0; vb < 4; ++vb) { const bf16x8 vf = frag4_lds(wl + 10240 + (16 * vb + c16) * 32 + 8 * g);
        const f32x4 q = MFMA16(nakf, vf, z4); const f32x4 pl = MFMA16(tf, frag4_acc(q), z4); plf[vb] = frag4_acc(pl);
        f32x4 ol = MFMA16(mrbf, plf[vb], z4); ol = MFMA16(mrkf, vf, ol);
        ((f32x4*)(rec + RC_OL))[vb * 64 + lane] = ol; }
#pragma unroll
    for (int kb2 = 0; kb2 < 4; ++kb2) { const bf16x8 bbf = frag4_lds(wl + 12288 + (16 * kb2 + c16) * 32 + 8 * g), kkf = frag4_lds(wl + 14336 + (16 * kb2 + c16) * 32 + 8 * g);
#pragma unroll
        for (int kb = 0; kb < 4; ++kb) { const f32x4 gp4 = MFMA16(ahf[kb], bbf, z4);
            u32x2 w; w.x = pk2(gp4[0], gp4[1]); w.y = pk2(gp4[2], gp4[3]); *(u32x2*)((bf16_t*)(rec + RC_GT) + (16 * kb2 + c16) * 64 + 16 * kb + 4 * g) = w; }
#pragma unroll
        for (int vb = 0; vb < 4; ++vb) { f32x4 sl = MFMA16(plf[vb], bbf, z4); sl = MFMA16(frag4_lds(wl + 10240 + (16 * vb + c16) * 32 + 8 * g), kkf, sl);
            u32x2 w; w.x = pk2(sl[0], sl[1]); w.y = pk2(sl[2], sl[3]); ((u32x2*)(rec + RC_SL))[(vb * 4 + kb2) * 64 + lane] = w; } }
    WAVE_SYNC();
}
DI void phase_rw_local(KP p, lptr lds) {
    const int tid = TID(), lane = tid & 63, wave = RFL(tid >> 6);
    constexpr int NITEM = NB * RH * RC_NSUB;
    for (int it = blockIdx.x * 8 + wave; it < NITEM; it += gridDim.x * 8) rw_local_item(p, lds + wave * 16384, it, lane);
}
constexpr int RS_STR = 144;
DI void phase_rw_scan(KP p, lptr lds, int unit) {
    const int tid = TID(), lane = tid & 63, wid = RFL(tid >> 6), g = lane >> 4, c16 = lane & 15;
    const int vb = wid >> 1, kb0 = 2 * (wid & 1), hd = unit % RH, b = unit / RH;
    const unsigned char* rec0 = p->ws + WS_RC + (size_t)unit * RC_NSUB * RC_BYTES;
    float* SCO = (float*)(p->ws + WS_SCO) + (size_t)b * S * MIX + hd * 64;
    f32x4 st[2]; st[0] = (f32x4){0.f, 0.f, 0.f, 0.f}; st[1] = st[0];
    __syncthreads();
    for (int j = 0; j < RC_NSUB; ++j) { const unsigned char* rec = rec0 + (size_t)j * RC_BYTES; const lptr img = lds + (j & 1) * (64 * RS_STR);
        bf16x8 gt[2][2]; u32x2 slw[2]; float gam[2];
#pragma unroll
        for (int tl = 0; tl < 2; ++tl) { const int kcol = 16 * (kb0 + tl) + c16;
#pragma unroll
            for (int ks = 0; ks < 2; ++ks) gt[tl][ks] = *(const bf16x8*)((const bf16_t*)(rec + RC_GT) + kcol * 64 + 32 * ks + 8 * g);
            slw[tl] = ((const u32x2*)(rec + RC_SL))[(vb * 4 + kb0 + tl) * 64 + lane]; gam[tl] = ((const float*)(rec + RC_GAM))[kcol]; }
        bf16x8 rh[2]; f32x4 ol = (f32x4){0.f, 0.f, 0.f, 0.f};
        if (wid < 4) {
#pragma unroll
            for (int ks = 0; ks < 2; ++ks) rh[ks] = *(const bf16x8*)((const bf16_t*)(rec + RC_RH) + c16 * 64 + 32 * ks + 8 * g);
            ol = ((const f32x4*)(rec + RC_OL))[wid * 64 + lane]; }
#pragma unroll
        for (int tl = 0; tl < 2; ++tl)
#pragma unroll
            for (int e = 0; e < 4; ++e) *(LAS bf16_t*)(img + (16 * vb + 4 * g + e) * RS_STR + (16 * (kb0 + tl) + c16) * 2) = f2bf(st[tl][e]);
        __syncthreads();
        bf16x8 af[2];
#pragma unroll
        for (int ks = 0; ks < 2; ++ks) af[ks] = *(const LAS bf16x8*)(img + (16 * vb + c16) * RS_STR + (32 * ks + 8 * g) * 2);
        if (wid < 4) {
            f32x4 o = ol;
#pragma unroll
            for (int ks = 0; ks < 2; ++ks) o = MFMA16(rh[ks], *(const LAS bf16x8*)(img + (16 * wid + c16) * RS_STR + (32 * ks + 8 * g) * 2), o);
#pragma unroll
            for (int e = 0; e < 4; ++e) SCO[(size_t)(16 * j + 4 * g + e) * MIX + 16 * wid + c16] = o[e]; }
#pragma unroll
        for (int tl = 0; tl < 2; ++tl) { f32x4 nw = (f32x4){0.f, 0.f, 0.f, 0.f};
#pragma unroll
            for (int ks = 0; ks < 2; ++ks) nw = MFMA16(af[ks], gt[tl][ks], nw);
            st[tl][0] = st[tl][0] * gam[tl] + nw[0] + bflo(slw[tl].x); st[tl][1] = st[tl][1] * gam[tl] + nw[1] + bfhi(slw[tl].x);
            st[tl][2] = st[tl][2] * gam[tl] + nw[2] + bflo(slw[tl].y); st[tl][3] = st[tl][3] * gam[tl] + nw[3] + bfhi(slw[tl].y); }
    }
}

DI void phase_rw_post(KP p, int layer) {
    const size_t gt = (size_t)blockIdx.x * 512 + TID(), NGT = (size_t)gridDim.x * 512;
    const bf16_t* Z = (const bf16_t*)(p->ws + WS_Z); const float* SCO = (const float*)(p->ws + WS_SCO); const float* BON = (const float*)(p->ws + WS_BON);
    const float* lg = p->in[I_LNXG] + (size_t)layer * MIX; const float* lbv = p->in[I_LNXB] + (size_t)layer * MIX;
    for (size_t i = gt; i < (size_t)M * (MIX / 16); i += NGT) { const size_t m = i / (MIX / 16); const int c0 = (int)(i % (MIX / 16)) * 16, hd = c0 >> 6; const int t = (int)(m % S), b = (int)(m / S);
        float o[16]; float s1 = 0.f; const float* osrc = (t < FX_T) ? (const float*)(p->ws + WS_OEXC) + ((size_t)b * FX_T + t) * MIX + c0 : SCO + m * MIX + c0;
#pragma unroll
        for (int j = 0; j < 4; ++j) { const f32x4 v = *(const f32x4*)(osrc + 4 * j); o[4 * j] = v[0]; o[4 * j + 1] = v[1]; o[4 * j + 2] = v[2]; o[4 * j + 3] = v[3]; s1 += (v[0] + v[1]) + (v[2] + v[3]); }
        s1 += __shfl_xor(s1, 1); s1 += __shfl_xor(s1, 2); const float mean = s1 * (1.f / 64.f); float s2 = 0.f;
#pragma unroll
        for (int j = 0; j < 16; ++j) { o[j] -= mean; s2 += o[j] * o[j]; }
        s2 += __shfl_xor(s2, 1); s2 += __shfl_xor(s2, 2); const float rstd = frsq(s2 * (1.f / 64.f) + RW_LN_EPS);
        const float bon = BON[m * RH + hd]; const float* vsrc = (const float*)(p->ws + WS_SCI) + (((size_t)b * RH + hd) * S + t) * 384 + 192 + (c0 & 63);
        const bf16_t* gp = Z + m * ZLD + C_RG + c0; bf16_t* yp = (bf16_t*)(p->ws + WS_Y) + m * (4 * MIX) + 2 * MIX + c0;
        unsigned w[8];
#pragma unroll
        for (int j = 0; j < 16; j += 2) { const float y0 = (o[j] * rstd * lg[c0 + j] + lbv[c0 + j] + bon * vsrc[j]) * fsilu(bf2f(gp[j])), y1 = (o[j + 1] * rstd * lg[c0 + j + 1] + lbv[c0 + j + 1] + bon * vsrc[j + 1]) * fsilu(bf2f(gp[j + 1]));
            w[j >> 1] = pk2(y0, y1); }
        *(u32x4*)(yp) = (u32x4){w[0], w[1], w[2], w[3]}; *(u32x4*)(yp + 8) = (u32x4){w[4], w[5], w[6], w[7]}; }
}

DI void phase_ln(KP p, int layer) {
    const int tid = TID(), lane = tid & 63, wave = tid >> 6;
    const float alpha = sqrtf(sqrtf(2.f * (float)L));
    const float* hprev = (layer == 0) ? p->in[I_X] : (const float*)(p->ws + WS_H); const float* outf = (const float*)(p->ws + WS_OUTF);
    float* hnew = (layer == L - 1) ? p->out : (float*)(p->ws + WS_H); bf16_t* xn = (bf16_t*)(p->ws + WS_XN);
    const float* lg = p->in[I_LNG] + (size_t)layer * D; const float* lbv = p->in[I_LNB] + (size_t)layer * D;
    constexpr int NV = D / 256;
    for (size_t m = (size_t)blockIdx.x * 8 + wave; m < (size_t)M; m += (size_t)gridDim.x * 8) {
        f32x4 v[NV]; float s = 0.f;
#pragma unroll
        for (int j = 0; j < NV; ++j) { const f32x4 a = *(const f32x4*)(hprev + m * D + 256 * j + 4 * lane), o = *(const f32x4*)(outf + m * D + 256 * j + 4 * lane); v[j] = a * alpha + o; s += (v[j][0] + v[j][1]) + (v[j][2] + v[j][3]); }
#pragma unroll
        for (int o = 1; o < 64; o <<= 1) s += __shfl_xor(s, o);
        const float mean = s * (1.f / D); float s2 = 0.f;
#pragma unroll
        for (int j = 0; j < NV; ++j) { v[j] = v[j] - mean; s2 += (v[j][0] * v[j][0] + v[j][1] * v[j][1]) + (v[j][2] * v[j][2] + v[j][3] * v[j][3]); }
#pragma unroll
        for (int o = 1; o < 64; o <<= 1) s2 += __shfl_xor(s2, o);
        const float rstd = 1.f / sqrtf(s2 * (1.f / D) + LN_EPS);
#pragma unroll
        for (int j = 0; j < NV; ++j) { const f32x4 g4 = *(const f32x4*)(lg + 256 * j + 4 * lane), b4 = *(const f32x4*)(lbv + 256 * j + 4 * lane); const f32x4 y = v[j] * rstd * g4 + b4;
            *(f32x4*)(hnew + m * D + 256 * j + 4 * lane) = y; u32x2 w; w.x = pk2(y[0], y[1]); w.y = pk2(y[2], y[3]); *(u32x2*)(xn + m * D + 256 * j + 4 * lane) = w; }
    }
}
constexpr int FX_NS_HG = 3 * MIX / 64, FX_NS_RW = RW_MIX / 64, FX_NSTRIP = FX_NS_HG + FX_NS_RW + 1;
DI void phase_fx_project(KP p, int layer, lptr lds, int strip) {
    const int tid = TID(), c = tid & 63, kg = tid >> 6;
    const float* hsrc = (layer == 0) ? p->in[I_X] : (const float*)(p->ws + WS_H);
    LAS float* HR = (LAS float*)lds;
    __syncthreads();
    for (int i = tid; i < FX_ROWS * D / 4; i += 512) { const int r = i / (D / 4), k4 = i % (D / 4); const size_t m = (size_t)(r / FX_T) * S + (r % FX_T);
        *(LAS f32x4*)(HR + r * D + 4 * k4) = *(const f32x4*)(hsrc + m * D + 4 * k4); }
    __syncthreads();
    int col0, ncol, ldw; const float* W;
    if (strip < FX_NS_HG) { col0 = C_HQ + 64 * strip; ncol = 64; ldw = IN_COLS; W = p->in[I_WIN] + (size_t)layer * D * IN_COLS + col0; }
    else if (strip < FX_NS_HG + FX_NS_RW) { col0 = C_RM + 64 * (strip - FX_NS_HG); ncol = 64; ldw = IN_COLS; W = p->in[I_WIN] + (size_t)layer * D * IN_COLS + col0; }
    else { col0 = C_VD; ncol = 32; ldw = 32; W = p->in[I_V1] + (size_t)(layer > 0 ? layer - 1 : 0) * D * 32; if (layer == 0) ncol = 0; }
    float acc[FX_ROWS];
#pragma unroll
    for (int r = 0; r < FX_ROWS; ++r) acc[r] = 0.f;
    if (c < ncol) {
        for (int k = kg * (D / 8); k < (kg + 1) * (D / 8); ++k) { const float w = W[(size_t)k * ldw + c];
#pragma unroll
            for (int r = 0; r < FX_ROWS; ++r) acc[r] += HR[r * D + k] * w; } }
    __syncthreads();
    LAS float* RED = (LAS float*)lds;
#pragma unroll
    for (int r = 0; r < FX_ROWS; ++r) RED[(kg * FX_ROWS + r) * 64 + c] = acc[r];
    __syncthreads();
    for (int i = tid; i < FX_ROWS * 64; i += 512) { const int r = i >> 6, cc = i & 63; float s = 0.f;
#pragma unroll
        for (int g = 0; g < 8; ++g) s += RED[(g * FX_ROWS + r) * 64 + cc];
        if (cc < ncol) ((float*)(p->ws + WS_ZF))[(size_t)r * ZLD + col0 + cc] = s; }
}
DI float wave_sum64(float v) {
#pragma unroll
    for (int o = 1; o < 64; o <<= 1) v += __shfl_xor(v, o);
    return v; }
DI void fx_rwkv(KP p, int layer, int item, int lane) {
    const int hd = item % RH, b = item / RH, ch = hd * 64 + lane;
    const float* ZF = (const float*)(p->ws + WS_ZF) + (size_t)b * FX_T * ZLD;
    const float* mu = p->in[I_MU] + (size_t)layer * RW_MIX;
    const float mur = mu[ch], muk = mu[MIX + ch], muv = mu[2 * MIX + ch], muw = mu[3 * MIX + lane], mua = mu[3 * MIX + 64 + lane];
    const float muvd = (layer > 0 && lane < 32) ? p->in[I_VMU][(size_t)(layer - 1) * 32 + lane] : 0.f;
    const float* w2 = p->in[I_W2] + (size_t)layer * 64 * MIX + ch; const float* a2 = p->in[I_A2] + (size_t)layer * 64 * MIX + ch;
    const float* v2 = p->in[I_V2] + (size_t)(layer > 0 ? layer - 1 : 0) * 32 * MIX + ch;
    const float w0 = p->in[I_W0][(size_t)layer * MIX + ch], a0 = p->in[I_A0][(size_t)layer * MIX + ch], kq = p->in[I_KK][(size_t)layer * MIX + ch], ka = p->in[I_KA][(size_t)layer * MIX + ch], rk = p->in[I_RK][(size_t)layer * MIX + ch];
    const float v0 = p->in[I_V0][(size_t)(layer > 0 ? layer - 1 : 0) * MIX + ch];
    float rv[FX_T], kv[FX_T], vv[FX_T], tw[FX_T], ad[FX_T], vd[FX_T];
    { float pr = 0.f, pk = 0.f, pv = 0.f, pw = 0.f, pa = 0.f, pvd = 0.f;
#pragma unroll
      for (int t = 0; t < FX_T; ++t) { const float* z = ZF + (size_t)t * ZLD;
          const float cr = z[C_RM + ch], ck = z[C_RM + MIX + ch], cv = z[C_RM + 2 * MIX + ch], cw = z[C_RM + 3 * MIX + lane], ca = z[C_RM + 3 * MIX + 64 + lane], cvd = (layer > 0 && lane < 32) ? z[C_VD + lane] : 0.f;
          rv[t] = cr + (pr - cr) * mur; kv[t] = ck + (pk - ck) * muk; vv[t] = cv + (pv - cv) * muv;
          tw[t] = tanhf(cw + (pw - cw) * muw); ad[t] = ca + (pa - ca) * mua; vd[t] = cvd + (pvd - cvd) * muvd;
          pr = cr; pk = ck; pv = cv; pw = cw; pa = ca; pvd = cvd; } }
    float lwv[FX_T], lav[FX_T], lvv[FX_T];
#pragma unroll
    for (int t = 0; t < FX_T; ++t) { lwv[t] = 0.f; lav[t] = 0.f; lvv[t] = 0.f; }
#pragma unroll 8
    for (int j = 0; j < 64; ++j) { const float w2j = w2[(size_t)j * MIX], a2j = a2[(size_t)j * MIX];
#pragma unroll
        for (int t = 0; t < FX_T; ++t) { lwv[t] += __shfl(tw[t], j) * w2j; lav[t] += __shfl(ad[t], j) * a2j; } }
    if (layer > 0) {
#pragma unroll 8
        for (int j = 0; j < 32; ++j) { const float v2j = v2[(size_t)j * MIX];
#pragma unroll
            for (int t = 0; t < FX_T; ++t) lvv[t] += __shfl(vd[t], j) * v2j; } }
    float xs[2 * FX_T - 1], ys[2 * FX_T - 1];
#pragma unroll
    for (int t = 0; t < FX_T; ++t) { const float r = rv[t], k = kv[t], lw = lwv[t], la = lav[t], lv = lvv[t]; float v = vv[t];
        const float wlog = -(fmaxf(-(w0 + lw), 0.f) + log1pf(expf(-fabsf(w0 + lw)))) - 0.5f, decay = expf(-expf(wlog));
        const float a = 1.f / (1.f + expf(-(a0 + la)));
        const size_t m = (size_t)b * S + t; float* VF = (float*)(p->ws + WS_VF) + m * MIX;
        if (layer == 0) VF[ch] = v; else { const float vf = VF[ch]; v = v + (vf - v) / (1.f + expf(-(v0 + lv))); }
        float kk = k * kq; const float nrm = sqrtf(wave_sum64(kk * kk)); kk = kk / fmaxf(nrm, 1e-12f);
        const float k2 = k * (1.f + (a - 1.f) * ka);
        const float bon = wave_sum64(r * k2 * rk);
        float* SCI = (float*)(p->ws + WS_SCI) + (((size_t)b * RH + hd) * S + t) * 384;
        SCI[lane] = r; SCI[64 + lane] = decay; SCI[128 + lane] = k2; SCI[192 + lane] = v; SCI[256 + lane] = -kk; SCI[320 + lane] = kk * a;
        if (lane == 0) ((float*)(p->ws + WS_BON))[m * RH + hd] = bon;
        { const float an = -kk, bn = kk * a; float sa = 0.f, ov = 0.f;
          const int nt = (t == 0) ? 0 : 2 * t - 1;
#pragma unroll
          for (int i = 0; i < 2 * FX_T - 1; ++i) if (i < nt) { sa += xs[i] * wave_sum64(ys[i] * an); ys[i] *= decay; ov += xs[i] * wave_sum64(ys[i] * r); }
          if (t > 0) { ov += sa * wave_sum64(bn * r); }
          ov += v * wave_sum64(k2 * r);
#pragma unroll
          for (int i = 0; i < 2 * FX_T - 1; ++i) { if (t > 0 && i == nt) { xs[i] = sa; ys[i] = bn; } if (i == ((t == 0) ? 0 : nt + 1)) { xs[i] = v; ys[i] = k2; } }
          ((float*)(p->ws + WS_OEXC))[((size_t)b * FX_T + t) * MIX + ch] = ov; } }
}
DI void fx_hgrn(KP p, int layer, int item, int lane) {
    const int h = item % HH, b = item / HH;
    const float* ZF = (const float*)(p->ws + WS_ZF) + (size_t)b * FX_T * ZLD; const float* LBp = (const float*)(p->ws + SM_LB);
    float q[FX_T][2], kx[FX_T][2], Bc[FX_T][2], iv[FX_T][2];
#pragma unroll
    for (int u = 0; u < 2; ++u) { const int d = h * 128 + lane + 64 * u; const float lb = LBp[(size_t)layer * MIX + d]; float run = 0.f;
#pragma unroll
        for (int t = 0; t < FX_T; ++t) { const float* z = ZF + (size_t)t * ZLD; const float zf = z[C_HF + d]; q[t][u] = z[C_HQ + d]; iv[t][u] = z[C_HI + d];
            const float sg = 1.f / (1.f + expf(-zf)); run += logf(lb + (1.f - lb) * sg); Bc[t][u] = run; kx[t][u] = (1.f - lb) * (1.f - sg); } }
    float* OEX = (float*)(p->ws + WS_OEX) + (size_t)item * FX_T * 128;
#pragma unroll
    for (int t = 0; t < FX_T; ++t) { float o0 = 0.f, o1 = 0.f;
#pragma unroll
        for (int s = 0; s <= t; ++s) { const float c = wave_sum64(q[t][0] * kx[s][0] * expf(Bc[t][0] - Bc[s][0]) + q[t][1] * kx[s][1] * expf(Bc[t][1] - Bc[s][1])); o0 += c * iv[s][0]; o1 += c * iv[s][1]; }
        OEX[t * 128 + lane] = o0; OEX[t * 128 + 64 + lane] = o1; }
}
DI void phase_fx_fix(KP p, int layer) {
    const int tid = TID(), lane = tid & 63, gw = blockIdx.x * 8 + (tid >> 6), NGW = gridDim.x * 8;
    for (int it = gw; it < NB * RH + NB * HH; it += NGW) { if (it < NB * RH) fx_rwkv(p, layer, it, lane); else fx_hgrn(p, layer, it - NB * RH, lane); }
}
constexpr int NWAVES = 8, LDS_RING = 131072, MISC_OFF = LDS_RING + 320, LDS_BYTES = 147456;
constexpr int CW_BAR = 4096, CW_WQ = 16384;
enum { PH_INPROJ = 0, PH_RWPREP, PH_RWLOC, PH_MIX, PH_RWPOST, PH_BRANCH, PH_SUM, PH_OUT, PH_LN, PH_COUNT };
constexpr int U_SCAN = NB * RH, U_HG = NB * HH, U_HGC = NB * HH * (S / 64), U_AA = NB * AH * (S / 128), U_AD = NB * SH * (S / 256), U_MIX = U_SCAN + U_HG + U_AA + U_AD;

struct Args { Params p; int do_pro, l_lo, l_hi, ph_lo, ph_hi, mega, pad0, pad1; };

#ifndef EMU
#define XB_TMO      128
#define XB_XCNT(j)  (256  + 64 * (j))
#define XB_XSUB(j)  (1280 + 64 * (j))
#define XB_XGEN(j)  (2304 + 64 * (j))
#define XB_TOP      3328
#define XB_TOPGEN   3392
#define XCD_BAR_WORDS 3456
#define XB_SPIN_CAP (1u << 18)
__device__ __forceinline__ unsigned xb_ld(unsigned* p)              { return __hip_atomic_load(p, __ATOMIC_RELAXED, __HIP_MEMORY_SCOPE_AGENT); }
__device__ __forceinline__ unsigned xb_add(unsigned* p, unsigned v) { return __hip_atomic_fetch_add(p, v, __ATOMIC_RELAXED, __HIP_MEMORY_SCOPE_AGENT); }
__device__ __forceinline__ unsigned xb_xcc_id() { return (unsigned)__builtin_amdgcn_s_getreg((3 << 11) | 20) & 0xFu; }
#define XB_SPIN(cond, bar) do { unsigned _sp = 0; while (cond) { __builtin_amdgcn_s_sleep(1); \
    if ((++_sp & 255u) == 0u) { if (xb_ld(&(bar)[XB_TMO])) break; if (_sp > XB_SPIN_CAP) { atomicAdd(&(bar)[XB_TMO], 1u); break; } } } } while (0)
struct XcdBarrier { unsigned* bar; unsigned x; volatile LAS unsigned* st; };
__device__ __forceinline__ XcdBarrier xcd_barrier_post(unsigned* bar, volatile LAS unsigned* st) {
    XcdBarrier b; b.bar = bar; b.x = xb_xcc_id(); b.st = st;
    if (threadIdx.x == 0) (void)xb_add(&bar[XB_XCNT(b.x)], 1u);
    return b;
}
__device__ __forceinline__ void xcd_barrier_complete(unsigned* bar, unsigned x, unsigned& nloc, unsigned& nx) {
    const unsigned G = gridDim.x * gridDim.y * gridDim.z;
    unsigned sum, cnt, mine, sp = 0u;
    for (;;) {
        sum = 0u; cnt = 0u; mine = 0u;
#pragma unroll
        for (unsigned j = 0; j < 16; ++j) { const unsigned c = xb_ld(&bar[XB_XCNT(j)]); sum += c; cnt += (c > 0u) ? 1u : 0u; mine = (j == x) ? c : mine; }
        if (sum == G) break;
        __builtin_amdgcn_s_sleep(1);
        if ((++sp & 255u) == 0u) { if (xb_ld(&bar[XB_TMO])) break; if (sp > XB_SPIN_CAP) { atomicAdd(&bar[XB_TMO], 1u); break; } }
    }
    nloc = mine > 0u ? mine : 1u; nx = cnt > 0u ? cnt : 1u;
}
__device__ __forceinline__ void xcd_barrier(const XcdBarrier& b) {
    asm volatile("s_waitcnt vmcnt(0)" ::: "memory");
    __syncthreads();
    if (threadIdx.x == 0) {
        unsigned* bar = b.bar;
        __builtin_amdgcn_s_waitcnt(0);
        unsigned nloc = b.st[0], nx = b.st[1];
        if (nloc == 0u) { xcd_barrier_complete(bar, b.x, nloc, nx); b.st[0] = nloc; b.st[1] = nx; }
        const unsigned old = xb_add(&bar[XB_XSUB(b.x)], 1u);
        const unsigned gen = old / nloc;
        if (old + 1u == (gen + 1u) * nloc) {
            __builtin_amdgcn_fence(__ATOMIC_RELEASE, "agent");
            asm volatile("s_waitcnt vmcnt(0)" ::: "memory");
            const unsigned og = xb_add(&bar[XB_TOP], 1u);
            const unsigned tg = og / nx;
            if (og + 1u == (tg + 1u) * nx) xb_add(&bar[XB_TOPGEN], 1u);
            else XB_SPIN(xb_ld(&bar[XB_TOPGEN]) == tg, bar);
            __builtin_amdgcn_fence(__ATOMIC_ACQUIRE, "agent");
            xb_add(&bar[XB_XGEN(b.x)], 1u);
            asm volatile("s_waitcnt vmcnt(0)" ::: "memory");
        } else {
            XB_SPIN(xb_ld(&bar[XB_XGEN(b.x)]) == gen, bar);
            __builtin_amdgcn_fence(__ATOMIC_ACQUIRE, "agent");
            asm volatile("s_waitcnt vmcnt(0)" ::: "memory");
        }
    }
    __syncthreads();
}
#endif

DI int next_unit(unsigned* head, lptr lds) {
    LAS int* slot = (LAS int*)(lds + MISC_OFF + 64);
    __syncthreads();
#ifdef EMU
    if (threadIdx.x == 0) { *slot = (int)(*head); *head += 1; }
#else
    if (threadIdx.x == 0) *slot = (int)__hip_atomic_fetch_add(head, 1u, __ATOMIC_RELAXED, __HIP_MEMORY_SCOPE_AGENT);
#endif
    __syncthreads();
    return *slot;
}

#ifndef DBG_PHMASK
#define DBG_PHMASK 0xffff
#endif
struct BranchOrder {
    pg8::StaticOrder so;
    DM bool next(int i, pg8::Unit& u) const { if (!so.next(i, u)) return false; u.ka = (u.pn / (D / 256)) * MIX; return true; }
    DM void a_ready(const pg8::Unit&) const {}
    DM void done(const pg8::Unit&) const {}
};
#ifndef PROBE_REP
#define PROBE_REP 0
#endif
#ifndef PROBE_PREPSEL
#define PROBE_PREPSEL 7
#endif
#ifndef PROBE_MIXREP
#define PROBE_MIXREP 15
#endif
#ifndef DBG_MIXMASK
#define DBG_MIXMASK 15
#endif
DI void run_phase(KP p, int rep, int l, int ph, lptr lds) {
    unsigned char* ws = p->ws;
    if (!((DBG_PHMASK >> ph) & 1)) return;
    if (ph == PH_INPROJ) {
        pg8::Gemm g{(const bf16_t*)(ws + WS_XN), (const bf16_t*)(ws + WS_WIN) + (size_t)l * NP * D, M, NP, D, D, D};
        EpiInproj E{(bf16_t*)(ws + WS_Z), ZLD, (bf16_t*)(ws + WS_RHO), CG0 / 256};
#ifndef EMU
        pg8::StaticOrder so; so.init(M, NP, gridDim.x, blockIdx.x);
        pg8::gemm_phase<EpiInproj, pg8::StaticOrder, true, true, D, D, D>((LAS unsigned char*)lds, g, so, E);
#endif
        for (int s = blockIdx.x; s < FX_NSTRIP; s += gridDim.x) phase_fx_project(p, l, lds, s);
    } else if (ph == PH_RWPREP) {
        const int psel = rep ? PROBE_PREPSEL : 7;
        if (psel & 1) phase_rw_prep(p, l);
        if (psel & 2) phase_fx_fix(p, l);
        if (psel & 4) for (int u = blockIdx.x; u < U_HGC; u += gridDim.x) phase_hg_local(p, l, lds, u);
    } else if (ph == PH_RWLOC) {
        phase_rw_local(p, lds);
    } else if (ph == PH_MIX) {
        unsigned* head = (unsigned*)(ws + WS_CTL) + CW_WQ + 64 * l + (rep ? 32 * 64 : 0);
        for (;;) { int u = next_unit(head, lds); if (u >= U_MIX) break;
            const int mm = rep ? PROBE_MIXREP : DBG_MIXMASK;
            if (u < U_SCAN) { if (mm & 1) phase_rw_scan(p, lds, u); continue; } u -= U_SCAN;
            if (u < U_HG) { if (mm & 2) phase_hg_scan(p, u); continue; } u -= U_HG;
            if (u < U_AA) { if (mm & 4) phase_att_a(p, l, lds, u); continue; } u -= U_AA;
            if (mm & 8) phase_att_d(p, l, lds, u); }
    } else if (ph == PH_RWPOST) {
        phase_rw_post(p, l);
        for (int u = blockIdx.x; u < U_HGC; u += gridDim.x) phase_hg_out(p, l, lds, u);
    } else if (ph == PH_BRANCH) {
        pg8::Gemm g{(const bf16_t*)(ws + WS_Y), (const bf16_t*)(ws + WS_WBR) + (size_t)l * 4 * D * MIX, M, 4 * D, MIX, 4 * MIX, MIX};
        EpiGateP E{(bf16_t*)(ws + WS_P), 4 * D, (const bf16_t*)(ws + WS_RHO)};
#ifndef EMU
        BranchOrder bo; bo.so.init(M, 4 * D, gridDim.x, blockIdx.x);
        pg8::gemm_phase<EpiGateP, BranchOrder, true, true, 4 * MIX, MIX, MIX>((LAS unsigned char*)lds, g, bo, E);
#endif
    } else if (ph == PH_SUM) {
        const size_t gt = (size_t)blockIdx.x * 512 + TID(), NGT = (size_t)gridDim.x * 512; const u32x4* P4 = (const u32x4*)(ws + WS_P); u32x4* MG4 = (u32x4*)(ws + WS_MG);
        for (size_t i = gt; i < (size_t)M * D / 8; i += NGT) { const size_t m = i / (D / 8), c = i % (D / 8); const u32x4* src = P4 + m * (4 * D / 8) + c;
            const u32x4 a0 = src[0], a1 = src[D / 8], a2 = src[2 * (D / 8)], a3 = src[3 * (D / 8)]; u32x4 o;
            o.x = pk2((bflo(a0.x) + bflo(a1.x)) + (bflo(a2.x) + bflo(a3.x)), (bfhi(a0.x) + bfhi(a1.x)) + (bfhi(a2.x) + bfhi(a3.x))); o.y = pk2((bflo(a0.y) + bflo(a1.y)) + (bflo(a2.y) + bflo(a3.y)), (bfhi(a0.y) + bfhi(a1.y)) + (bfhi(a2.y) + bfhi(a3.y)));
            o.z = pk2((bflo(a0.z) + bflo(a1.z)) + (bflo(a2.z) + bflo(a3.z)), (bfhi(a0.z) + bfhi(a1.z)) + (bfhi(a2.z) + bfhi(a3.z))); o.w = pk2((bflo(a0.w) + bflo(a1.w)) + (bflo(a2.w) + bflo(a3.w)), (bfhi(a0.w) + bfhi(a1.w)) + (bfhi(a2.w) + bfhi(a3.w)));
            MG4[i] = o; }
    } else if (ph == PH_OUT) {
        pg8::Gemm g{(const bf16_t*)(ws + WS_MG), (const bf16_t*)(ws + WS_WOUT) + (size_t)l * D * D, M, D, D, D, D};
        EpiF32 E{(float*)(ws + WS_OUTF), D};
#ifndef EMU
        pg8::StaticOrder so; so.init(M, D, gridDim.x, blockIdx.x);
        pg8::gemm_phase<EpiF32, pg8::StaticOrder, true, true, D, D, D>((LAS unsigned char*)lds, g, so, E);
#endif
    } else if (ph == PH_LN) {
        phase_ln(p, l);
    }
}

#ifndef EMU
__global__ void __launch_bounds__(NWAVES * 64, 2) fwd(Args a) {
    extern __shared__ __attribute__((aligned(16))) unsigned char lds_raw[];
    lptr lds = (lptr)lds_raw;
    volatile LAS unsigned* MISC = (volatile LAS unsigned*)(lds + MISC_OFF);
    for (int u = threadIdx.x; u < (LDS_BYTES - LDS_RING) / 4; u += NWAVES * 64) ((LAS unsigned*)(lds + LDS_RING))[u] = 0u;
    __syncthreads();
    typedef const __attribute__((address_space(4))) Args* KA;
    KA ka = (KA)__builtin_amdgcn_kernarg_segment_ptr();
    const int mega = ka->mega, do_pro = ka->do_pro, l_lo = ka->l_lo, l_hi = ka->l_hi, ph_lo = ka->ph_lo, ph_hi = ka->ph_hi;
    auto kp = [&]() -> KP { KA k2 = ka; asm volatile("" : "+s"(k2)); return &k2->p; };
    XcdBarrier bar; bar.bar = (unsigned*)(ka->p.ws + WS_CTL) + CW_BAR; bar.x = 0; bar.st = nullptr;
    if (mega) bar = xcd_barrier_post((unsigned*)(ka->p.ws + WS_CTL) + CW_BAR, MISC + 8);
#define SEAM() do { if (mega) xcd_barrier(bar); } while (0)
    if (do_pro != 0 && ((DBG_PHMASK >> 8) & 1) != 0) { phase_prologue(kp(), lds); SEAM(); }
    for (int l = l_lo; l < l_hi; ++l) {
        if (ph_lo <= PH_INPROJ && PH_INPROJ < ph_hi) { run_phase(kp(), 0, l, PH_INPROJ, lds); SEAM(); if ((PROBE_REP >> PH_INPROJ) & 1) { run_phase(kp(), 1, l, PH_INPROJ, lds); SEAM(); } }
        if (ph_lo <= PH_RWPREP && PH_RWPREP < ph_hi) { run_phase(kp(), 0, l, PH_RWPREP, lds); SEAM(); if ((PROBE_REP >> PH_RWPREP) & 1) { run_phase(kp(), 1, l, PH_RWPREP, lds); SEAM(); } }
        if (ph_lo <= PH_RWLOC && PH_RWLOC < ph_hi) { run_phase(kp(), 0, l, PH_RWLOC, lds); SEAM(); if ((PROBE_REP >> PH_RWLOC) & 1) { run_phase(kp(), 1, l, PH_RWLOC, lds); SEAM(); } }
        if (ph_lo <= PH_MIX && PH_MIX < ph_hi) { run_phase(kp(), 0, l, PH_MIX, lds); SEAM(); if ((PROBE_REP >> PH_MIX) & 1) { run_phase(kp(), 1, l, PH_MIX, lds); SEAM(); } }
        if (ph_lo <= PH_RWPOST && PH_RWPOST < ph_hi) { run_phase(kp(), 0, l, PH_RWPOST, lds); SEAM(); if ((PROBE_REP >> PH_RWPOST) & 1) { run_phase(kp(), 1, l, PH_RWPOST, lds); SEAM(); } }
        if (ph_lo <= PH_BRANCH && PH_BRANCH < ph_hi) { run_phase(kp(), 0, l, PH_BRANCH, lds); SEAM(); if ((PROBE_REP >> PH_BRANCH) & 1) { run_phase(kp(), 1, l, PH_BRANCH, lds); SEAM(); } }
        if (ph_lo <= PH_SUM && PH_SUM < ph_hi) { run_phase(kp(), 0, l, PH_SUM, lds); SEAM(); if ((PROBE_REP >> PH_SUM) & 1) { run_phase(kp(), 1, l, PH_SUM, lds); SEAM(); } }
        if (ph_lo <= PH_OUT && PH_OUT < ph_hi) { run_phase(kp(), 0, l, PH_OUT, lds); SEAM(); if ((PROBE_REP >> PH_OUT) & 1) { run_phase(kp(), 1, l, PH_OUT, lds); SEAM(); } }
        if (ph_lo <= PH_LN && PH_LN < ph_hi) { run_phase(kp(), 0, l, PH_LN, lds); SEAM(); }
    }
#undef SEAM
}

#ifndef MK_MEGA
#define MK_MEGA 1
#endif
extern "C" void kernel_launch(void* const* d_in, const int* in_sizes, int n_in, void* d_out, int out_size, void* d_ws, size_t ws_size, hipStream_t stream) {
    static int grid = 0;
    if (grid == 0) {
        if (n_in != 25 || in_sizes[0] != M * D || out_size != M * D || ws_size < WS_END) { fprintf(stderr, "kernel_launch: shape/workspace mismatch (n_in %d, in0 %d, out %d, ws %zu need %zu)\n", n_in, n_in > 0 ? in_sizes[0] : -1, out_size, ws_size, (size_t)WS_END); grid = -1; return; }
        int dev = 0, cus = 0, per_cu = 0;
        if (hipGetDevice(&dev) != hipSuccess || hipDeviceGetAttribute(&cus, hipDeviceAttributeMultiprocessorCount, dev) != hipSuccess) { grid = -1; return; }
        if (hipFuncSetAttribute((const void*)fwd, hipFuncAttributeMaxDynamicSharedMemorySize, LDS_BYTES) != hipSuccess) { fprintf(stderr, "kernel_launch: hipFuncSetAttribute failed\n"); grid = -1; return; }
        if (hipOccupancyMaxActiveBlocksPerMultiprocessor(&per_cu, (const void*)fwd, NWAVES * 64, LDS_BYTES) != hipSuccess || per_cu < 1) fprintf(stderr, "kernel_launch: occupancy query says %d\n", per_cu);
        (void)hipGetLastError();
        grid = cus;
    }
    if (grid < 0) return;
    (void)hipMemsetAsync((char*)d_ws + WS_CTL, 0, CTL_BYTES, stream);
    Args a{};
    for (int i = 0; i < 25; ++i) a.p.in[i] = (const float*)d_in[i];
    a.p.out = (float*)d_out; a.p.ws = (unsigned char*)d_ws;
    if (MK_MEGA) {
        a.do_pro = 1; a.l_lo = 0; a.l_hi = L; a.ph_lo = 0; a.ph_hi = PH_COUNT; a.mega = 1;
        hipLaunchKernelGGL(fwd, dim3(grid), dim3(NWAVES * 64), LDS_BYTES, stream, a);
    } else {
        a.mega = 0; a.do_pro = 1; a.l_lo = 0; a.l_hi = 0; a.ph_lo = 0; a.ph_hi = 0;
        hipLaunchKernelGGL(fwd, dim3(grid), dim3(NWAVES * 64), LDS_BYTES, stream, a);
        a.do_pro = 0;
        for (int l = 0; l < L; ++l) for (int ph = 0; ph < PH_COUNT; ++ph) { a.l_lo = l; a.l_hi = l + 1; a.ph_lo = ph; a.ph_hi = ph + 1;
            hipLaunchKernelGGL(fwd, dim3(grid), dim3(NWAVES * 64), LDS_BYTES, stream, a); }
    }
}
#endif
```

Baseline: 14.82 ms.

## Fuse RWKV prep into chunk-local pass, drop SCI scratch and one grid barrier

The separate RWKV prep phase, which wrote six fp32 per-channel streams (r, decay, k, v, a, b) to a large scratch buffer, is removed. The chunk-local kernel now reads the projection output directly, does the token shift, LoRA MFMAs, key normalisation and in-chunk decay prefix itself, and keeps only v in a smaller buffer for the post pass. This cuts a large round trip of global memory traffic and one mega-kernel barrier per layer. It also offsets the fx_project strip assignment so those strips go to blocks that finish the GEMM tiles early. The cost is more work inside each local item: redundant loads of the previous row, a cross-lane prefix scan of the log-decay, and fewer parallel items during prep.

Result: faster. 13.84 ms (-6.6%).

```diff
diff --git a/kernel.hip b/kernel.hip
--- a/kernel.hip
+++ b/kernel.hip
@@ -48,8 +48,8 @@
 constexpr size_t WS_MG = al256(WS_P + (size_t)M * 4 * D * 2);
 constexpr size_t WS_OUTF = al256(WS_MG + (size_t)M * D * 2);
 constexpr size_t WS_VF = al256(WS_OUTF + (size_t)M * D * 4);
-constexpr size_t WS_SCI = al256(WS_VF + (size_t)M * MIX * 4);
-constexpr size_t WS_SCO = al256(WS_SCI + (size_t)M * MIX * 6 * 4);
+constexpr size_t WS_VV = al256(WS_VF + (size_t)M * MIX * 4);
+constexpr size_t WS_SCO = al256(WS_VV + (size_t)M * MIX * 4);
 constexpr size_t WS_BON = al256(WS_SCO + (size_t)M * MIX * 4);
 constexpr size_t HG_CHUNKS = (size_t)NB * (MIX / 128) * (S / 64);
 constexpr size_t WS_HGQF = al256(WS_BON + (size_t)M * RH * 4);
@@ -791,109 +791,81 @@
             const float gate = bf2f(Z[(row0 + t) * ZLD + C_HG + e_col]);
             ((bf16_t*)(p->ws + WS_Y))[(row0 + t) * (4 * MIX) + 1 * MIX + e_col] = f2bf(ot[tb][e] * frsq(ss * (1.f / 128.f) + RMS_EPS) * gnorm * fsilu(gate)); }
 }
-DI f32x4 lerp4(const bf16_t* zc, const bf16_t* zp, bool hp, const float* mu) {
-    const u32x2 c = *(const u32x2*)zc; u32x2 pv = (u32x2){0u, 0u}; if (hp) pv = *(const u32x2*)zp; const f32x4 m4 = *(const f32x4*)mu;
-    f32x4 o; const float c0 = bflo(c.x), c1 = bfhi(c.x), c2 = bflo(c.y), c3 = bfhi(c.y);
-    o[0] = c0 + (bflo(pv.x) - c0) * m4[0]; o[1] = c1 + (bfhi(pv.x) - c1) * m4[1]; o[2] = c2 + (bflo(pv.y) - c2) * m4[2]; o[3] = c3 + (bfhi(pv.y) - c3) * m4[3]; return o; }
-DI void rw_prep_item(KP p, int layer, int item, int lane) {
-    const int r = lane & 31, hh = lane >> 5;
-    const int hd = item % RH, tt = item / RH;
-    const size_t m = (size_t)tt * 32 + r; const int t = (int)(m % S), b = (int)(m / S); const bool hp = t > 0;
-    const bf16_t* Z = (const bf16_t*)(p->ws + WS_Z); const bf16_t* zc = Z + m * ZLD; const bf16_t* zp = hp ? zc - ZLD : zc;
-    const float* mu = p->in[I_MU] + (size_t)layer * RW_MIX;
-    bf16x8 xw[4], xa[4], xv[2];
-#pragma unroll
-    for (int s = 0; s < 4; ++s) { const int jj = 16 * s + 8 * hh;
-        const f32x4 w0v = lerp4(zc + C_RM + 3 * MIX + jj, zp + C_RM + 3 * MIX + jj, hp, mu + 3 * MIX + jj), w1v = lerp4(zc + C_RM + 3 * MIX + jj + 4, zp + C_RM + 3 * MIX + jj + 4, hp, mu + 3 * MIX + jj + 4);
-        xw[s] = pack8(tanhf(w0v[0]), tanhf(w0v[1]), tanhf(w0v[2]), tanhf(w0v[3]), tanhf(w1v[0]), tanhf(w1v[1]), tanhf(w1v[2]), tanhf(w1v[3]));
-        const f32x4 a0v = lerp4(zc + C_RM + 3 * MIX + 64 + jj, zp + C_RM + 3 * MIX + 64 + jj, hp, mu + 3 * MIX + 64 + jj), a1v = lerp4(zc + C_RM + 3 * MIX + 64 + jj + 4, zp + C_RM + 3 * MIX + 64 + jj + 4, hp, mu + 3 * MIX + 64 + jj + 4);
-        xa[s] = pack8(a0v[0], a0v[1], a0v[2], a0v[3], a1v[0], a1v[1], a1v[2], a1v[3]); SCHED_FENCE(); }
-    if (layer > 0) { const float* vmu = p->in[I_VMU] + (size_t)(layer - 1) * 32;
-#pragma unroll
-        for (int s = 0; s < 2; ++s) { const int jj = 16 * s + 8 * hh;
-            const f32x4 v0v = lerp4(zc + C_VD + jj, zp + C_VD + jj, hp, vmu + jj), v1v = lerp4(zc + C_VD + jj + 4, zp + C_VD + jj + 4, hp, vmu + jj + 4);
-            xv[s] = pack8(v0v[0], v0v[1], v0v[2], v0v[3], v1v[0], v1v[1], v1v[2], v1v[3]); } }
-    else { xv[0] = xw[0]; xv[1] = xw[0]; }
-    const bf16_t* W2T = (const bf16_t*)(p->ws + SM_W2T) + (size_t)layer * MIX * 64; const bf16_t* A2T = (const bf16_t*)(p->ws + SM_A2T) + (size_t)layer * MIX * 64;
-    const bf16_t* V2T = (const bf16_t*)(p->ws + SM_V2T) + (size_t)layer * MIX * 32;
-    float* SCI = (float*)(p->ws + WS_SCI) + (((size_t)b * RH + hd) * S + t) * 384;
-    float* VF = (float*)(p->ws + WS_VF) + m * MIX;
-    const float* w0 = p->in[I_W0] + (size_t)layer * MIX; const float* a0 = p->in[I_A0] + (size_t)layer * MIX; const float* kkp = p->in[I_KK] + (size_t)layer * MIX;
-    const float* kap = p->in[I_KA] + (size_t)layer * MIX; const float* rkp = p->in[I_RK] + (size_t)layer * MIX; const float* v0 = p->in[I_V0] + (size_t)(layer > 0 ? layer - 1 : 0) * MIX;
-    float ssq = 0.f;
-#pragma unroll 1
-    for (int cg = 0; cg < 8; ++cg) {
-        const int ch = hd * 64 + 32 * (cg >> 2) + 8 * (cg & 3) + 4 * hh;
-        const f32x4 k4 = lerp4(zc + C_RM + MIX + ch, zp + C_RM + MIX + ch, hp, mu + MIX + ch), kq = *(const f32x4*)(kkp + ch);
-        ssq += (k4[0] * kq[0] * k4[0] * kq[0] + k4[1] * kq[1] * k4[1] * kq[1]) + (k4[2] * kq[2] * k4[2] * kq[2] + k4[3] * kq[3] * k4[3] * kq[3]); }
-    ssq += __shfl_xor(ssq, 32);
-    const float kinv = 1.f / fmaxf(sqrtf(ssq), 1e-12f);
-    float bon = 0.f;
-#pragma unroll 1
-    for (int cb = 0; cb < 2; ++cb) {
-        const int chA = hd * 64 + 32 * cb + r;
-        f32x16 lw, la, lv;
-#pragma unroll
-        for (int i = 0; i < 16; ++i) { lw[i] = 0.f; la[i] = 0.f; lv[i] = 0.f; }
-#pragma unroll
-        for (int s = 0; s < 4; ++s) { lw = MFMA32(*(const bf16x8*)(W2T + (size_t)chA * 64 + 16 * s + 8 * hh), xw[s], lw);
-                                      la = MFMA32(*(const bf16x8*)(A2T + (size_t)chA * 64 + 16 * s + 8 * hh), xa[s], la); }
-        if (layer > 0) {
-#pragma unroll
-            for (int s = 0; s < 2; ++s) lv = MFMA32(*(const bf16x8*)(V2T + (size_t)chA * 32 + 16 * s + 8 * hh), xv[s], lv); }
-#pragma unroll
-        for (int gq = 0; gq < 4; ++gq) { f32x4 o_w, o_k, o_a, o_b; const int cl = 32 * cb + 8 * gq + 4 * hh, ch = hd * 64 + cl;
-            const f32x4 r4 = lerp4(zc + C_RM + ch, zp + C_RM + ch, hp, mu + ch), k4 = lerp4(zc + C_RM + MIX + ch, zp + C_RM + MIX + ch, hp, mu + MIX + ch);
-            f32x4 v4 = lerp4(zc + C_RM + 2 * MIX + ch, zp + C_RM + 2 * MIX + ch, hp, mu + 2 * MIX + ch);
-            const f32x4 w04 = *(const f32x4*)(w0 + ch), a04 = *(const f32x4*)(a0 + ch), kq = *(const f32x4*)(kkp + ch), ka4 = *(const f32x4*)(kap + ch), rk4 = *(const f32x4*)(rkp + ch);
-            if (layer == 0) { if (t >= FX_T) *(f32x4*)(VF + ch) = v4; }
-            else { const f32x4 vf = *(const f32x4*)(VF + ch), v04 = *(const f32x4*)(v0 + ch);
-#pragma unroll
-                for (int e = 0; e < 4; ++e) v4[e] = v4[e] + (vf[e] - v4[e]) * fsigmoid(v04[e] + lv[4 * gq + e]); }
-#pragma unroll
-            for (int e = 0; e < 4; ++e) { const int i = 4 * gq + e;
-                const float wlog = -fsoftplus(-(w04[e] + lw[i])) - 0.5f; o_w[e] = fexp(-fexp(wlog));
-                const float a = fsigmoid(a04[e] + la[i]);
-                const float kk = k4[e] * kq[e] * kinv; const float k2 = k4[e] * (1.f + (a - 1.f) * ka4[e]);
-                bon += r4[e] * k2 * rk4[e];
-                o_k[e] = k2; o_a[e] = -kk; o_b[e] = kk * a; }
-            if (t >= FX_T) {
-            *(f32x4*)(SCI + 0 * 64 + cl) = r4; *(f32x4*)(SCI + 1 * 64 + cl) = o_w; *(f32x4*)(SCI + 2 * 64 + cl) = o_k;
-            *(f32x4*)(SCI + 3 * 64 + cl) = v4; *(f32x4*)(SCI + 4 * 64 + cl) = o_a; *(f32x4*)(SCI + 5 * 64 + cl) = o_b; } SCHED_FENCE(); }
-    }
-    bon += __shfl_xor(bon, 32);
-    if (hh == 0 && t >= FX_T) ((float*)(p->ws + WS_BON))[m * RH + hd] = bon;
-}
-DI void phase_rw_prep(KP p, int layer) {
-    const int tid = TID(), lane = tid & 63, wave = tid >> 6;
-    constexpr int NITEM = (M / 32) * RH;
-    for (int it = blockIdx.x * 8 + wave; it < NITEM; it += gridDim.x * 8) rw_prep_item(p, layer, it, lane);
-}
-
 constexpr int RC_GT = 0, RC_SL = 8192, RC_RH = 16384, RC_OL = 18432, RC_GAM = 22528, RC_BYTES = 22784;
 constexpr int RC_NSUB = S / 16;
 DI bf16x8 frag4_lds(lptr p) { const u32x2 w = *(const LAS u32x2*)p; u32x4 o; o.x = w.x; o.y = w.y; o.z = 0u; o.w = 0u; return __builtin_bit_cast(bf16x8, o); }
 DI bf16x8 frag4_acc(const f32x4& x) { u32x4 o; o.x = pk2(x[0], x[1]); o.y = pk2(x[2], x[3]); o.z = 0u; o.w = 0u; return __builtin_bit_cast(bf16x8, o); }
-DI void rw_local_item(KP p, lptr wl, int item, int lane) {
-    const int j = item % RC_NSUB, bh = item / RC_NSUB, g = lane >> 4, c16 = lane & 15;
-    const float* SCI = (const float*)(p->ws + WS_SCI) + ((size_t)bh * S + (size_t)j * 16) * 384;
+DI float gbf(const bf16_t* p) { return bf2f(*p); }
+DI void rw_local_item(KP p, int layer, lptr wl, int item, int lane) {
+    const int j = item % RC_NSUB, bh = item / RC_NSUB, hd = bh % RH, b = bh / RH, g = lane >> 4, c16 = lane & 15;
+    const int t0 = 16 * j; const size_t m0 = (size_t)b * S + t0;
     unsigned char* rec = p->ws + WS_RC + (size_t)item * RC_BYTES;
-    { float at[16], vt[16], bt[16], kt[16]; float lw = 0.f, gp = 1.f;
-#pragma unroll
-      for (int t = 0; t < 16; ++t) { const float* s = SCI + t * 384 + lane; const float rr = s[0], w = s[64], k = s[128], v = s[192], a = s[256], b = s[320];
-          lw += flog(w); const float gt = fexp(lw), gi = fexp(-lw);
-          at[t] = a * gp; vt[t] = v; bt[t] = b * gi; kt[t] = k * gi; gp = gt;
-          *(LAS bf16_t*)(wl + t * 128 + lane * 2) = f2bf(at[t]); *(LAS bf16_t*)(wl + 2048 + t * 128 + lane * 2) = f2bf(rr * gt);
-          *(LAS bf16_t*)(wl + 4096 + t * 128 + lane * 2) = f2bf(bt[t]); *(LAS bf16_t*)(wl + 6144 + t * 128 + lane * 2) = f2bf(kt[t]); }
-      ((float*)(rec + RC_GAM))[lane] = gp;
-#pragma unroll
-      for (int hfl = 0; hfl < 2; ++hfl) { u32x4 w0, w1, w2, w3; const int t0 = 8 * hfl;
-          w0.x = pk2(at[t0], at[t0 + 1]); w0.y = pk2(at[t0 + 2], at[t0 + 3]); w0.z = pk2(at[t0 + 4], at[t0 + 5]); w0.w = pk2(at[t0 + 6], at[t0 + 7]);
-          w1.x = pk2(vt[t0], vt[t0 + 1]); w1.y = pk2(vt[t0 + 2], vt[t0 + 3]); w1.z = pk2(vt[t0 + 4], vt[t0 + 5]); w1.w = pk2(vt[t0 + 6], vt[t0 + 7]);
-          w2.x = pk2(bt[t0] * gp, bt[t0 + 1] * gp); w2.y = pk2(bt[t0 + 2] * gp, bt[t0 + 3] * gp); w2.z = pk2(bt[t0 + 4] * gp, bt[t0 + 5] * gp); w2.w = pk2(bt[t0 + 6] * gp, bt[t0 + 7] * gp);
-          w3.x = pk2(kt[t0] * gp, kt[t0 + 1] * gp); w3.y = pk2(kt[t0 + 2] * gp, kt[t0 + 3] * gp); w3.z = pk2(kt[t0 + 4] * gp, kt[t0 + 5] * gp); w3.w = pk2(kt[t0 + 6] * gp, kt[t0 + 7] * gp);
-          *(LAS u32x4*)(wl + 8192 + lane * 32 + 16 * hfl) = w0; *(LAS u32x4*)(wl + 10240 + lane * 32 + 16 * hfl) = w1;
-          *(LAS u32x4*)(wl + 12288 + lane * 32 + 16 * hfl) = w2; *(LAS u32x4*)(wl + 14336 + lane * 32 + 16 * hfl) = w3; } }
+    const bf16_t* Z = (const bf16_t*)(p->ws + WS_Z); const float* mu = p->in[I_MU] + (size_t)layer * RW_MIX;
+    bf16x8 xw[2], xa[2], xv; xv = (bf16x8){0, 0, 0, 0, 0, 0, 0, 0};
+    { const bf16_t* cur = Z + (m0 + c16) * ZLD; const bool hp = (t0 + c16) > 0; const bf16_t* prv = hp ? cur - ZLD : cur;
+#pragma unroll
+      for (int ks = 0; ks < 2; ++ks) { const int jj = 32 * ks + 8 * g;
+          const u32x4 cw = *(const u32x4*)(cur + C_RM + 3 * MIX + jj), ca = *(const u32x4*)(cur + C_RM + 3 * MIX + 64 + jj); u32x4 pw = (u32x4){0u, 0u, 0u, 0u}, pa = pw;
+          if (hp) { pw = *(const u32x4*)(prv + C_RM + 3 * MIX + jj); pa = *(const u32x4*)(prv + C_RM + 3 * MIX + 64 + jj); }
+          const f32x4 m0v = *(const f32x4*)(mu + 3 * MIX + jj), m1v = *(const f32x4*)(mu + 3 * MIX + jj + 4), n0v = *(const f32x4*)(mu + 3 * MIX + 64 + jj), n1v = *(const f32x4*)(mu + 3 * MIX + 64 + jj + 4);
+#define LRP(c, q, m) ((c) + ((q) - (c)) * (m))
+          xw[ks] = pack8(tanhf(LRP(bflo(cw.x), bflo(pw.x), m0v[0])), tanhf(LRP(bfhi(cw.x), bfhi(pw.x), m0v[1])), tanhf(LRP(bflo(cw.y), bflo(pw.y), m0v[2])), tanhf(LRP(bfhi(cw.y), bfhi(pw.y), m0v[3])),
+                         tanhf(LRP(bflo(cw.z), bflo(pw.z), m1v[0])), tanhf(LRP(bfhi(cw.z), bfhi(pw.z), m1v[1])), tanhf(LRP(bflo(cw.w), bflo(pw.w), m1v[2])), tanhf(LRP(bfhi(cw.w), bfhi(pw.w), m1v[3])));
+          xa[ks] = pack8(LRP(bflo(ca.x), bflo(pa.x), n0v[0]), LRP(bfhi(ca.x), bfhi(pa.x), n0v[1]), LRP(bflo(ca.y), bflo(pa.y), n0v[2]), LRP(bfhi(ca.y), bfhi(pa.y), n0v[3]),
+                         LRP(bflo(ca.z), bflo(pa.z), n1v[0]), LRP(bfhi(ca.z), bfhi(pa.z), n1v[1]), LRP(bflo(ca.w), bflo(pa.w), n1v[2]), LRP(bfhi(ca.w), bfhi(pa.w), n1v[3])); }
+      if (layer > 0) { const float* vmu = p->in[I_VMU] + (size_t)(layer - 1) * 32 + 8 * g; const u32x4 cv = *(const u32x4*)(cur + C_VD + 8 * g); u32x4 pv = (u32x4){0u, 0u, 0u, 0u}; if (hp) pv = *(const u32x4*)(prv + C_VD + 8 * g);
+          const f32x4 m0v = *(const f32x4*)vmu, m1v = *(const f32x4*)(vmu + 4);
+          xv = pack8(LRP(bflo(cv.x), bflo(pv.x), m0v[0]), LRP(bfhi(cv.x), bfhi(pv.x), m0v[1]), LRP(bflo(cv.y), bflo(pv.y), m0v[2]), LRP(bfhi(cv.y), bfhi(pv.y), m0v[3]),
+                     LRP(bflo(cv.z), bflo(pv.z), m1v[0]), LRP(bfhi(cv.z), bfhi(pv.z), m1v[1]), LRP(bflo(cv.w), bflo(pv.w), m1v[2]), LRP(bfhi(cv.w), bfhi(pv.w), m1v[3])); }
+#undef LRP
+    }
+    const bf16_t* W2T = (const bf16_t*)(p->ws + SM_W2T) + (size_t)layer * MIX * 64; const bf16_t* A2T = (const bf16_t*)(p->ws + SM_A2T) + (size_t)layer * MIX * 64;
+    const bf16_t* V2T = (const bf16_t*)(p->ws + SM_V2T) + (size_t)layer * MIX * 32;
+    const bf16_t* zg = Z + (m0 + 4 * g) * ZLD + C_RM + hd * 64 + c16; const bool hpg = (t0 + 4 * g) > 0;
+    float ssq[4] = {0.f, 0.f, 0.f, 0.f};
+#pragma unroll
+    for (int cb = 0; cb < 4; ++cb) { const int ch = hd * 64 + 16 * cb + c16; const float mk = mu[MIX + ch], kk0 = p->in[I_KK][(size_t)layer * MIX + ch]; float pk = hpg ? gbf(zg - ZLD + MIX + 16 * cb) : 0.f;
+#pragma unroll
+        for (int e = 0; e < 4; ++e) { const float ck = gbf(zg + (size_t)e * ZLD + MIX + 16 * cb), kk = (ck + (pk - ck) * mk) * kk0; ssq[e] += kk * kk; pk = ck; } }
+#pragma unroll
+    for (int e = 0; e < 4; ++e) { float s = ssq[e]; s += __shfl_xor(s, 1); s += __shfl_xor(s, 2); s += __shfl_xor(s, 4); s += __shfl_xor(s, 8); ssq[e] = 1.f / fmaxf(sqrtf(s), 1e-12f); }
+    float bon[4] = {0.f, 0.f, 0.f, 0.f};
+#pragma unroll 1
+    for (int cb = 0; cb < 4; ++cb) { const int chl = 16 * cb + c16, ch = hd * 64 + chl; const f32x4 z4 = (f32x4){0.f, 0.f, 0.f, 0.f};
+        f32x4 lw = z4, la = z4, lv = z4;
+#pragma unroll
+        for (int ks = 0; ks < 2; ++ks) { lw = MFMA16(xw[ks], *(const bf16x8*)(W2T + (size_t)ch * 64 + 32 * ks + 8 * g), lw); la = MFMA16(xa[ks], *(const bf16x8*)(A2T + (size_t)ch * 64 + 32 * ks + 8 * g), la); }
+        if (layer > 0) lv = MFMA16(xv, *(const bf16x8*)(V2T + (size_t)ch * 32 + 8 * g), lv);
+        const float mr = mu[ch], mk = mu[MIX + ch], mv = mu[2 * MIX + ch];
+        const float w0 = p->in[I_W0][(size_t)layer * MIX + ch], a0 = p->in[I_A0][(size_t)layer * MIX + ch], kk0 = p->in[I_KK][(size_t)layer * MIX + ch], ka = p->in[I_KA][(size_t)layer * MIX + ch];
+        const float rk = p->in[I_RK][(size_t)layer * MIX + ch], v0 = p->in[I_V0][(size_t)(layer > 0 ? layer - 1 : 0) * MIX + ch];
+        const bf16_t* zc = zg + 16 * cb;
+        float pr = 0.f, pk = 0.f, pv = 0.f; if (hpg) { pr = gbf(zc - ZLD); pk = gbf(zc - ZLD + MIX); pv = gbf(zc - ZLD + 2 * MIX); }
+        float rr[4], lg[4], k2[4], vv[4], kn[4], aa[4];
+#pragma unroll
+        for (int e = 0; e < 4; ++e) { const int tl = 4 * g + e, tq = t0 + tl; const float cr = gbf(zc + (size_t)e * ZLD), ck = gbf(zc + (size_t)e * ZLD + MIX), cv = gbf(zc + (size_t)e * ZLD + 2 * MIX);
+            rr[e] = cr + (pr - cr) * mr; const float k = ck + (pk - ck) * mk; float v = cv + (pv - cv) * mv; pr = cr; pk = ck; pv = cv;
+            const float wlog = -fsoftplus(-(w0 + lw[e])) - 0.5f; aa[e] = fsigmoid(a0 + la[e]);
+            float* VF = (float*)(p->ws + WS_VF) + (m0 + tl) * MIX + ch;
+            if (layer == 0) { if (tq >= FX_T) *VF = v; } else { const float vf = *VF; v = v + (vf - v) * fsigmoid(v0 + lv[e]); }
+            if (tq >= FX_T) ((float*)(p->ws + WS_VV))[(m0 + tl) * MIX + ch] = v;
+            kn[e] = k * kk0 * ssq[e]; k2[e] = k * (1.f + (aa[e] - 1.f) * ka); vv[e] = v; lg[e] = -fexp(wlog);
+            bon[e] += rr[e] * k2[e] * rk; }
+        float pre[4]; pre[0] = lg[0]; pre[1] = pre[0] + lg[1]; pre[2] = pre[1] + lg[2]; pre[3] = pre[2] + lg[3];
+        const float G0 = __shfl(pre[3], c16), G1 = __shfl(pre[3], 16 + c16), G2 = __shfl(pre[3], 32 + c16), G3 = __shfl(pre[3], 48 + c16);
+        const float P = (g > 0 ? G0 : 0.f) + (g > 1 ? G1 : 0.f) + (g > 2 ? G2 : 0.f), tot = (G0 + G1) + (G2 + G3), gC = fexp(tot);
+        if (g == 0) ((float*)(rec + RC_GAM))[chl] = gC;
+        float av[4], bv[4], kv[4];
+#pragma unroll
+        for (int e = 0; e < 4; ++e) { const float lwt = P + pre[e], gt = fexp(lwt), gp = fexp(lwt - lg[e]), gi = fexp(-lwt); const int t = 4 * g + e;
+            av[e] = -kn[e] * gp; bv[e] = kn[e] * aa[e] * gi; kv[e] = k2[e] * gi;
+            *(LAS bf16_t*)(wl + t * 128 + chl * 2) = f2bf(av[e]); *(LAS bf16_t*)(wl + 2048 + t * 128 + chl * 2) = f2bf(rr[e] * gt);
+            *(LAS bf16_t*)(wl + 4096 + t * 128 + chl * 2) = f2bf(bv[e]); *(LAS bf16_t*)(wl + 6144 + t * 128 + chl * 2) = f2bf(kv[e]); }
+        *(LAS u32x2*)(wl + 8192 + chl * 32 + 8 * g) = (u32x2){pk2(av[0], av[1]), pk2(av[2], av[3])}; *(LAS u32x2*)(wl + 10240 + chl * 32 + 8 * g) = (u32x2){pk2(vv[0], vv[1]), pk2(vv[2], vv[3])};
+        *(LAS u32x2*)(wl + 12288 + chl * 32 + 8 * g) = (u32x2){pk2(bv[0] * gC, bv[1] * gC), pk2(bv[2] * gC, bv[3] * gC)}; *(LAS u32x2*)(wl + 14336 + chl * 32 + 8 * g) = (u32x2){pk2(kv[0] * gC, kv[1] * gC), pk2(kv[2] * gC, kv[3] * gC)}; }
+#pragma unroll
+    for (int e = 0; e < 4; ++e) { float bs = bon[e]; bs += __shfl_xor(bs, 1); bs += __shfl_xor(bs, 2); bs += __shfl_xor(bs, 4); bs += __shfl_xor(bs, 8);
+        if (c16 == 0 && t0 + 4 * g + e >= FX_T) ((float*)(p->ws + WS_BON))[(m0 + 4 * g + e) * RH + hd] = bs; }
     WAVE_SYNC();
     f32x4 nab = (f32x4){0.f, 0.f, 0.f, 0.f}, nak = nab, mrb = nab, mrk = nab;
 #pragma unroll
@@ -943,10 +915,10 @@
             u32x2 w; w.x = pk2(sl[0], sl[1]); w.y = pk2(sl[2], sl[3]); ((u32x2*)(rec + RC_SL))[(vb * 4 + kb2) * 64 + lane] = w; } }
     WAVE_SYNC();
 }
-DI void phase_rw_local(KP p, lptr lds) {
+DI void phase_rw_local(KP p, int layer, lptr lds) {
     const int tid = TID(), lane = tid & 63, wave = RFL(tid >> 6);
     constexpr int NITEM = NB * RH * RC_NSUB;
-    for (int it = blockIdx.x * 8 + wave; it < NITEM; it += gridDim.x * 8) rw_local_item(p, lds + wave * 16384, it, lane);
+    for (int it = blockIdx.x * 8 + wave; it < NITEM; it += gridDim.x * 8) rw_local_item(p, layer, lds + wave * 16384, it, lane);
 }
 constexpr int RS_STR = 144;
 DI void phase_rw_scan(KP p, lptr lds, int unit) {
@@ -1003,7 +975,7 @@
 #pragma unroll
         for (int j = 0; j < 16; ++j) { o[j] -= mean; s2 += o[j] * o[j]; }
         s2 += __shfl_xor(s2, 1); s2 += __shfl_xor(s2, 2); const float rstd = frsq(s2 * (1.f / 64.f) + RW_LN_EPS);
-        const float bon = BON[m * RH + hd]; const float* vsrc = (const float*)(p->ws + WS_SCI) + (((size_t)b * RH + hd) * S + t) * 384 + 192 + (c0 & 63);
+        const float bon = BON[m * RH + hd]; const float* vsrc = (const float*)(p->ws + WS_VV) + m * MIX + c0;
         const bf16_t* gp = Z + m * ZLD + C_RG + c0; bf16_t* yp = (bf16_t*)(p->ws + WS_Y) + m * (4 * MIX) + 2 * MIX + c0;
         unsigned w[8];
 #pragma unroll
@@ -1110,8 +1082,7 @@
         float kk = k * kq; const float nrm = sqrtf(wave_sum64(kk * kk)); kk = kk / fmaxf(nrm, 1e-12f);
         const float k2 = k * (1.f + (a - 1.f) * ka);
         const float bon = wave_sum64(r * k2 * rk);
-        float* SCI = (float*)(p->ws + WS_SCI) + (((size_t)b * RH + hd) * S + t) * 384;
-        SCI[lane] = r; SCI[64 + lane] = decay; SCI[128 + lane] = k2; SCI[192 + lane] = v; SCI[256 + lane] = -kk; SCI[320 + lane] = kk * a;
+        ((float*)(p->ws + WS_VV))[m * MIX + ch] = v;
         if (lane == 0) ((float*)(p->ws + WS_BON))[m * RH + hd] = bon;
         { const float an = -kk, bn = kk * a; float sa = 0.f, ov = 0.f;
           const int nt = (t == 0) ? 0 : 2 * t - 1;
@@ -1256,14 +1227,14 @@
         pg8::StaticOrder so; so.init(M, NP, gridDim.x, blockIdx.x);
         pg8::gemm_phase<EpiInproj, pg8::StaticOrder, true, true, D, D, D>((LAS unsigned char*)lds, g, so, E);
 #endif
-        for (int s = blockIdx.x; s < FX_NSTRIP; s += gridDim.x) phase_fx_project(p, l, lds, s);
+        { const int first = (M / 256) * (NP / 256) % (int)gridDim.x;
+          for (int s = ((int)blockIdx.x - first + (int)gridDim.x) % (int)gridDim.x; s < FX_NSTRIP; s += gridDim.x) phase_fx_project(p, l, lds, s); }
     } else if (ph == PH_RWPREP) {
         const int psel = rep ? PROBE_PREPSEL : 7;
-        if (psel & 1) phase_rw_prep(p, l);
+        if (psel & 1) phase_rw_local(p, l, lds);
         if (psel & 2) phase_fx_fix(p, l);
         if (psel & 4) for (int u = blockIdx.x; u < U_HGC; u += gridDim.x) phase_hg_local(p, l, lds, u);
     } else if (ph == PH_RWLOC) {
-        phase_rw_local(p, lds);
     } else if (ph == PH_MIX) {
         unsigned* head = (unsigned*)(ws + WS_CTL) + CW_WQ + 64 * l + (rep ? 32 * 64 : 0);
         for (;;) { int u = next_unit(head, lds); if (u >= U_MIX) break;
@@ -1319,7 +1290,6 @@
     for (int l = l_lo; l < l_hi; ++l) {
         if (ph_lo <= PH_INPROJ && PH_INPROJ < ph_hi) { run_phase(kp(), 0, l, PH_INPROJ, lds); SEAM(); if ((PROBE_REP >> PH_INPROJ) & 1) { run_phase(kp(), 1, l, PH_INPROJ, lds); SEAM(); } }
         if (ph_lo <= PH_RWPREP && PH_RWPREP < ph_hi) { run_phase(kp(), 0, l, PH_RWPREP, lds); SEAM(); if ((PROBE_REP >> PH_RWPREP) & 1) { run_phase(kp(), 1, l, PH_RWPREP, lds); SEAM(); } }
-        if (ph_lo <= PH_RWLOC && PH_RWLOC < ph_hi) { run_phase(kp(), 0, l, PH_RWLOC, lds); SEAM(); if ((PROBE_REP >> PH_RWLOC) & 1) { run_phase(kp(), 1, l, PH_RWLOC, lds); SEAM(); } }
         if (ph_lo <= PH_MIX && PH_MIX < ph_hi) { run_phase(kp(), 0, l, PH_MIX, lds); SEAM(); if ((PROBE_REP >> PH_MIX) & 1) { run_phase(kp(), 1, l, PH_MIX, lds); SEAM(); } }
         if (ph_lo <= PH_RWPOST && PH_RWPOST < ph_hi) { run_phase(kp(), 0, l, PH_RWPOST, lds); SEAM(); if ((PROBE_REP >> PH_RWPOST) & 1) { run_phase(kp(), 1, l, PH_RWPOST, lds); SEAM(); } }
         if (ph_lo <= PH_BRANCH && PH_BRANCH < ph_hi) { run_phase(kp(), 0, l, PH_BRANCH, lds); SEAM(); if ((PROBE_REP >> PH_BRANCH) & 1) { run_phase(kp(), 1, l, PH_BRANCH, lds); SEAM(); } }
```
